# Optimization experiments

Measured on AMD Instinct MI355X. Metric: run time of the kernel, lower is better.

The kernel has to match this reference:

```python
"""Hybrid decoder layer stack (parallel head groups, Hymba-style integration).

Each layer computes:
  h = RMSNorm(x)
  z = h @ W_in                  single combined projection, columns = [pool | q | k | v]
  A = causal multi-scale pooling mixer on the pool columns (4 channel groups, windows 2/4/8/16)
  B = causal dilated sliding-window attention (8 heads, partial rotary), each head mixing the
      (window, dilation) branches (128,1), (512,4), (2048,16) by their softmax denominators
  x = x + concat(A, B) @ W_out
  x = x + CrossAttn(RMSNorm(x), RMSNorm(mem))            4 heads over 256 memory tokens
  x = x + PEER(RMSNorm(x))                               product-key single-neuron experts
and a final RMSNorm.

Inputs: x (BATCH, SEQ, D_MODEL) f32, mem (BATCH, 256, D_MODEL) f32, positions (BATCH, SEQ) int32,
per-layer parameters stacked on a leading DEPTH axis.
Output: (BATCH, SEQ, D_MODEL).
"""
import jax, jax.numpy as jnp
from jax import lax

D_MODEL = 2048
BATCH = 4
SEQ = 4096
DEPTH = 1

MEM_LEN = 256
POOL_WIDTH = 1024
POOL_WINDOWS = (2, 4, 8, 16)
POOL_GROUPS = len(POOL_WINDOWS)
POOL_GROUP = POOL_WIDTH // POOL_GROUPS
ATTN_HEADS = 8
HEAD_DIM = 128
ATTN_WIDTH = ATTN_HEADS * HEAD_DIM
MIX_WIDTH = POOL_WIDTH + ATTN_WIDTH
IN_COLS = POOL_WIDTH + 3 * ATTN_WIDTH
DILATED_PAIRS = ((128, 1), (512, 4), (2048, 16))
BLOCK = 128
ROPE_THETA = 500000.0
ROPE_DIM = HEAD_DIM // 4
CROSS_HEADS = 4
CROSS_HEAD_DIM = 128
CROSS_WIDTH = CROSS_HEADS * CROSS_HEAD_DIM
PEER_KEYS = 128
PEER_EXPERTS = PEER_KEYS * PEER_KEYS
PEER_HEADS = 8
PEER_QUERY_DIM = 256
PEER_HALF = PEER_QUERY_DIM // 2
PEER_TOPK = 16
PEER_TOKEN_BLOCK = 128
EPS = 1e-6


def rmsnorm(x, g):
    xf = x.astype(jnp.float32)
    y = xf * lax.rsqrt(jnp.mean(xf * xf, axis=-1, keepdims=True) + EPS)
    return (y * g.astype(jnp.float32)).astype(x.dtype)


def rope_partial(t, positions):
    half = ROPE_DIM // 2
    inv = ROPE_THETA ** (-jnp.arange(0, ROPE_DIM, 2, dtype=jnp.float32) / ROPE_DIM)
    ang = positions.astype(jnp.float32)[..., None] * inv
    cos = jnp.cos(ang)[:, :, None, :]
    sin = jnp.sin(ang)[:, :, None, :]
    tr = t[..., :ROPE_DIM].astype(jnp.float32)
    x1, x2 = tr[..., :half], tr[..., half:]
    rot = jnp.concatenate([x1 * cos - x2 * sin, x2 * cos + x1 * sin], axis=-1)
    return jnp.concatenate([rot.astype(t.dtype), t[..., ROPE_DIM:]], axis=-1)


def causal_pool_mixer(p, w_pool, pool_scale):
    B, S, _ = p.shape
    pg = p.reshape(B, S, POOL_GROUPS, POOL_GROUP)
    c = jnp.cumsum(pg.astype(jnp.float32), axis=1)
    t = jnp.arange(S)
    pooled = []
    for g, w in enumerate(POOL_WINDOWS):
        cg = c[:, :, g]
        prev = jnp.pad(cg, ((0, 0), (w, 0), (0, 0)))[:, :S]
        cnt = jnp.minimum(t + 1, w).astype(jnp.float32)[None, :, None]
        pooled.append((cg - prev) / cnt)
    mixed = (jnp.stack(pooled, axis=2) - pg.astype(jnp.float32)).astype(p.dtype)
    y = jnp.einsum('bsgc,gce->bsge', mixed, w_pool) * pool_scale
    return y.reshape(B, S, POOL_WIDTH)


def dilated_branch(q, k, v, window, dilation):
    B, S, H, Dh = q.shape
    L = S // dilation
    w_sub = window // dilation
    nb = -(-L // BLOCK)
    Lp = nb * BLOCK

    def to_sub(t):
        t = t.reshape(B, L, dilation, H, Dh).transpose(0, 2, 3, 1, 4).reshape(B * dilation, H, L, Dh)
        t = jnp.pad(t, ((0, 0), (0, 0), (0, Lp - L), (0, 0)))
        return t.reshape(B * dilation, H, nb, BLOCK, Dh)

    def with_prev(t):
        prev = jnp.pad(t, ((0, 0), (0, 0), (1, 0), (0, 0), (0, 0)))[:, :, :nb]
        return jnp.concatenate([prev, t], axis=3)

    qs = to_sub(q)
    kk = with_prev(to_sub(k))
    vv = with_prev(to_sub(v))
    s = jnp.einsum('ghnqd,ghnkd->ghnqk', qs, kk).astype(jnp.float32)
    ql = jnp.arange(BLOCK)[:, None]
    kl = jnp.arange(2 * BLOCK)[None, :]
    dist = ql + BLOCK - kl
    key_idx = jnp.arange(nb)[:, None, None] * BLOCK - BLOCK + kl[None]
    mask = (dist >= 0) & (dist <= w_sub) & (key_idx >= 0)
    s = jnp.where(mask, s, -jnp.inf)
    m = jnp.max(s, axis=-1, keepdims=True)
    pe = jnp.exp(s - m)
    l = jnp.sum(pe, axis=-1, keepdims=True)
    o = jnp.einsum('ghnqk,ghnkd->ghnqd', pe, vv.astype(jnp.float32)) / l
    lse = (m + jnp.log(l))[..., 0]
    o = o.reshape(B, dilation, H, Lp, Dh)[:, :, :, :L].transpose(0, 3, 1, 2, 4).reshape(B, S, H, Dh)
    lse = lse.reshape(B, dilation, H, Lp)[..., :L].transpose(0, 3, 1, 2).reshape(B, S, H)
    return o, lse


def dilated_attention(q, k, v):
    outs, lses = [], []
    for window, dilation in DILATED_PAIRS:
        o, lse = dilated_branch(q, k, v, window, dilation)
        outs.append(o)
        lses.append(lse)
    wts = jax.nn.softmax(jnp.stack(lses, axis=-1), axis=-1)
    o = sum(wts[..., i, None] * outs[i] for i in range(len(outs)))
    return o.astype(q.dtype)


def memory_cross_attention(h, memn, w_cq, w_ck, w_cv, w_co):
    B, S, _ = h.shape
    M = memn.shape[1]
    q = (h @ w_cq).reshape(B, S, CROSS_HEADS, CROSS_HEAD_DIM) * (CROSS_HEAD_DIM ** -0.5)
    k = (memn @ w_ck).reshape(B, M, CROSS_HEADS, CROSS_HEAD_DIM)
    v = (memn @ w_cv).reshape(B, M, CROSS_HEADS, CROSS_HEAD_DIM)
    s = jnp.einsum('bshd,bmhd->bhsm', q, k).astype(jnp.float32)
    p = jax.nn.softmax(s, axis=-1).astype(v.dtype)
    o = jnp.einsum('bhsm,bmhd->bshd', p, v).reshape(B, S, CROSS_WIDTH)
    return o @ w_co


def peer_ffn(h, w_pq, sub_keys_1, sub_keys_2, w_u, w_v):
    B, S, D = h.shape
    T = B * S
    hf = h.reshape(T, D)
    q = (hf @ w_pq).reshape(T, PEER_HEADS, 2, PEER_HALF)
    s1 = jnp.einsum('thd,kd->thk', q[:, :, 0], sub_keys_1).astype(jnp.float32)
    s2 = jnp.einsum('thd,kd->thk', q[:, :, 1], sub_keys_2).astype(jnp.float32)
    v1, i1 = lax.top_k(s1, PEER_TOPK)
    v2, i2 = lax.top_k(s2, PEER_TOPK)
    cand = (v1[..., :, None] + v2[..., None, :]).reshape(T, PEER_HEADS, PEER_TOPK * PEER_TOPK)
    sc, ci = lax.top_k(cand, PEER_TOPK)
    e1 = jnp.take_along_axis(i1, ci // PEER_TOPK, axis=-1)
    e2 = jnp.take_along_axis(i2, ci % PEER_TOPK, axis=-1)
    experts = e1 * PEER_KEYS + e2
    gates = jax.nn.softmax(sc, axis=-1).astype(h.dtype)
    nblk = T // PEER_TOKEN_BLOCK
    idx = experts.reshape(nblk, PEER_TOKEN_BLOCK, PEER_HEADS * PEER_TOPK)
    gts = gates.reshape(nblk, PEER_TOKEN_BLOCK, PEER_HEADS * PEER_TOPK)

    def expert_block(args):
        hb, ib, gb = args
        u = jnp.take(w_u, ib, axis=0)
        a = jnp.einsum('td,tkd->tk', hb, u)
        c = gb * jax.nn.gelu(a)
        vv = jnp.take(w_v, ib, axis=0)
        return jnp.einsum('tk,tkd->td', c, vv)

    y = lax.map(expert_block, (hf.reshape(nblk, PEER_TOKEN_BLOCK, D), idx, gts))
    return y.reshape(B, S, D)


def setup_inputs(seed: int = 0) -> dict:
    key = jax.random.key(seed)
    ks = jax.random.split(key, 24)
    f32 = jnp.float32

    def nrm(k, shape, scale):
        return jax.random.normal(k, shape, f32) * scale

    def gain(k, shape):
        return 1.0 + 0.02 * jax.random.normal(k, shape, f32)

    offset = jax.random.randint(ks[2], (BATCH, 1), 0, 1024, dtype=jnp.int32)
    positions = offset + jnp.arange(SEQ, dtype=jnp.int32)[None, :]
    return {
        "x": nrm(ks[0], (BATCH, SEQ, D_MODEL), 1.0),
        "mem": nrm(ks[1], (BATCH, MEM_LEN, D_MODEL), 1.0),
        "positions": positions,
        "g_mix": gain(ks[3], (DEPTH, D_MODEL)),
        "w_in": nrm(ks[4], (DEPTH, D_MODEL, IN_COLS), D_MODEL ** -0.5),
        "w_pool": nrm(ks[5], (DEPTH, POOL_GROUPS, POOL_GROUP, POOL_GROUP), POOL_GROUP ** -0.5),
        "pool_scale": 1.0 + 0.1 * jax.random.normal(ks[6], (DEPTH, POOL_GROUPS, POOL_GROUP), f32),
        "w_out": nrm(ks[7], (DEPTH, MIX_WIDTH, D_MODEL), MIX_WIDTH ** -0.5),
        "g_cross": gain(ks[8], (DEPTH, D_MODEL)),
        "g_mem": gain(ks[9], (DEPTH, D_MODEL)),
        "w_cq": nrm(ks[10], (DEPTH, D_MODEL, CROSS_WIDTH), D_MODEL ** -0.5),
        "w_ck": nrm(ks[11], (DEPTH, D_MODEL, CROSS_WIDTH), D_MODEL ** -0.5),
        "w_cv": nrm(ks[12], (DEPTH, D_MODEL, CROSS_WIDTH), D_MODEL ** -0.5),
        "w_co": nrm(ks[13], (DEPTH, CROSS_WIDTH, D_MODEL), CROSS_WIDTH ** -0.5),
        "g_ffn": gain(ks[14], (DEPTH, D_MODEL)),
        "w_pq": nrm(ks[15], (DEPTH, D_MODEL, PEER_HEADS * PEER_QUERY_DIM), D_MODEL ** -0.5),
        "sub_keys_1": nrm(ks[16], (DEPTH, PEER_KEYS, PEER_HALF), PEER_HALF ** -0.5),
        "sub_keys_2": nrm(ks[17], (DEPTH, PEER_KEYS, PEER_HALF), PEER_HALF ** -0.5),
        "w_u": nrm(ks[18], (DEPTH, PEER_EXPERTS, D_MODEL), D_MODEL ** -0.5),
        "w_v": nrm(ks[19], (DEPTH, PEER_EXPERTS, D_MODEL), (PEER_HEADS * PEER_TOPK) ** -0.5),
        "g_final": gain(ks[20], (D_MODEL,)),
    }


def reference(x, mem, positions, g_mix, w_in, w_pool, pool_scale, w_out, g_cross, g_mem,
              w_cq, w_ck, w_cv, w_co, g_ffn, w_pq, sub_keys_1, sub_keys_2, w_u, w_v, g_final):
    B, S, _ = x.shape
    for i in range(DEPTH):
        h = rmsnorm(x, g_mix[i])
        z = h @ w_in[i]
        p = z[..., :POOL_WIDTH]
        q = z[..., POOL_WIDTH:POOL_WIDTH + ATTN_WIDTH].reshape(B, S, ATTN_HEADS, HEAD_DIM)
        k = z[..., POOL_WIDTH + ATTN_WIDTH:POOL_WIDTH + 2 * ATTN_WIDTH].reshape(B, S, ATTN_HEADS, HEAD_DIM)
        v = z[..., POOL_WIDTH + 2 * ATTN_WIDTH:].reshape(B, S, ATTN_HEADS, HEAD_DIM)
        pool_out = causal_pool_mixer(p, w_pool[i], pool_scale[i])
        q = rope_partial(q, positions) * (HEAD_DIM ** -0.5)
        k = rope_partial(k, positions)
        attn_out = dilated_attention(q, k, v).reshape(B, S, ATTN_WIDTH)
        x = x + jnp.concatenate([pool_out, attn_out], axis=-1) @ w_out[i]
        memn = rmsnorm(mem, g_mem[i])
        x = x + memory_cross_attention(rmsnorm(x, g_cross[i]), memn, w_cq[i], w_ck[i], w_cv[i], w_co[i])
        x = x + peer_ffn(rmsnorm(x, g_ffn[i]), w_pq[i], sub_keys_1[i], sub_keys_2[i], w_u[i], w_v[i])
    return rmsnorm(x, g_final)
```

## Files before the change

kernel.hip:

```cpp
#include <hip/hip_runtime.h>
#include <hip/hip_cooperative_groups.h>
#include <stdint.h>
#include <stdio.h>
namespace cg = cooperative_groups;

#ifndef ABL
#define ABL 0
#endif
#ifndef DUP_MASK
#define DUP_MASK 0
#endif
#ifndef MULTI_LAUNCH
#define MULTI_LAUNCH 0
#endif

#define DI __device__ __forceinline__
typedef unsigned short bfr;
using bf16x8 = __attribute__((ext_vector_type(8))) short;
using s16x4  = __attribute__((ext_vector_type(4))) short;
using f32x4  = __attribute__((ext_vector_type(4))) float;
using u32x4  = __attribute__((ext_vector_type(4))) unsigned;
using u32x2  = __attribute__((ext_vector_type(2))) unsigned;
using bf2    = __attribute__((ext_vector_type(2))) __bf16;
using f32x2  = __attribute__((ext_vector_type(2))) float;
using v6u    = __attribute__((ext_vector_type(6))) unsigned;
using v16f   = __attribute__((ext_vector_type(16))) float;
using v32f   = __attribute__((ext_vector_type(32))) float;

constexpr int T_TOK = 16384;
constexpr int NTHREADS = 512;
constexpr int SMEM_BYTES = 151552;
constexpr int NPHASE = 13;

struct Params {
  const float *x, *mem; const int* pos;
  const float *g_mix, *w_in, *w_pool, *pool_scale, *w_out, *g_cross, *g_mem, *w_cq, *w_ck, *w_cv, *w_co, *g_ffn, *w_pq,
              *sk1f, *sk2f, *w_u, *w_v, *g_final;
  float* out;
  bfr *wInT, *wPoolT, *wOutT, *wCqT, *wCkT, *wCvT, *wCoT, *wPqT, *sk1, *sk2;
  unsigned char *wU8, *wV8; float *su, *sv;
  bfr *hbuf, *memn, *kc, *vc;
  bfr *pbuf, *qbuf, *kbuf, *vbuf, *mixed, *ob; float* lse;
  float* xres; bfr *pq, *qc, *oc; int* idx; float* gates;
  unsigned* bar;
  float *rowss1, *rowss2; bfr* x2b;
};

DI unsigned pack2(float a, float b) { bf2 p; p[0] = (__bf16)a; p[1] = (__bf16)b; return __builtin_bit_cast(unsigned, p); }
DI float bflo(unsigned u) { return __uint_as_float(u << 16); }
DI float bfhi(unsigned u) { return __uint_as_float(u & 0xffff0000u); }
DI float wave_sum(float v) {
#pragma unroll
  for (int o = 32; o >= 1; o >>= 1) v += __shfl_xor(v, o);
  return v;
}
DI f32x4 mfma16(bf16x8 a, bf16x8 b, f32x4 c) { return __builtin_amdgcn_mfma_f32_16x16x32_bf16(a, b, c, 0, 0, 0); }
DI s16x4 tr_read(const char* p) {
  return __builtin_amdgcn_ds_read_tr16_b64_v4i16((s16x4 __attribute__((address_space(3)))*)(p));
}

DI void gemm_main(const bfr* __restrict__ A, int lda, const bfr* __restrict__ Bt, int ldb, int K, char* smem,
                  f32x4 (&acc)[4][4]) {
  const int tid = threadIdx.x, lane = tid & 63, wid = tid >> 6, wm = wid >> 1, wn = wid & 1, fr = lane & 15, fq = lane >> 4;
  const int lrow = tid >> 3, lc = tid & 7;
  const int sw = ((lc ^ (lrow & 7)) << 4);
  u32x4 ra[4], rb[2];
  const bfr* ga = A + (size_t)lrow * lda + lc * 8;
  const bfr* gb = Bt + (size_t)lrow * ldb + lc * 8;
#pragma unroll
  for (int m = 0; m < 4; ++m)
#pragma unroll
    for (int n = 0; n < 4; ++n) acc[m][n] = f32x4{0.f, 0.f, 0.f, 0.f};
  const int nk = K >> 6;
#pragma unroll
  for (int i = 0; i < 4; ++i) ra[i] = *(const u32x4*)(ga + (size_t)(64 * i) * lda);
#pragma unroll
  for (int i = 0; i < 2; ++i) rb[i] = *(const u32x4*)(gb + (size_t)(64 * i) * ldb);
  __syncthreads();
#pragma unroll
  for (int i = 0; i < 4; ++i) *(u32x4*)(smem + (lrow + 64 * i) * 128 + sw) = ra[i];
#pragma unroll
  for (int i = 0; i < 2; ++i) *(u32x4*)(smem + 32768 + (lrow + 64 * i) * 128 + sw) = rb[i];
  __syncthreads();
  for (int kt = 0; kt < nk; ++kt) {
    const char* cur = smem + (kt & 1) * 49152;
    char* nxt = smem + ((kt + 1) & 1) * 49152;
    const bool more = (kt + 1 < nk);
    if (more) {
#pragma unroll
      for (int i = 0; i < 4; ++i) ra[i] = *(const u32x4*)(ga + (size_t)(64 * i) * lda + (kt + 1) * 64);
#pragma unroll
      for (int i = 0; i < 2; ++i) rb[i] = *(const u32x4*)(gb + (size_t)(64 * i) * ldb + (kt + 1) * 64);
    }
#pragma unroll
    for (int kk = 0; kk < 2; ++kk) {
      bf16x8 af[4], bf[4];
      const int co = (((kk * 4 + fq) ^ (fr & 7)) << 4);
#pragma unroll
      for (int m = 0; m < 4; ++m) af[m] = *(const bf16x8*)(cur + (wm * 64 + m * 16 + fr) * 128 + co);
#pragma unroll
      for (int n = 0; n < 4; ++n) bf[n] = *(const bf16x8*)(cur + 32768 + (wn * 64 + n * 16 + fr) * 128 + co);
#pragma unroll
      for (int m = 0; m < 4; ++m)
#pragma unroll
        for (int n = 0; n < 4; ++n) acc[m][n] = mfma16(bf[n], af[m], acc[m][n]);
    }
    if (more) {
#pragma unroll
      for (int i = 0; i < 4; ++i) *(u32x4*)(nxt + (lrow + 64 * i) * 128 + sw) = ra[i];
#pragma unroll
      for (int i = 0; i < 2; ++i) *(u32x4*)(nxt + 32768 + (lrow + 64 * i) * 128 + sw) = rb[i];
    }
    __syncthreads();
  }
}

DI void tile_map(int id, int MT, int NT, int& mt, int& nt) {
  if ((NT & 7) == 0 && (MT & 31) == 0) {
    const int round = id >> 8, local = id & 255, xcd = local & 7, j = local >> 3, mtl = j & 3, ntl = j >> 2;
    const int MR = MT >> 5;
    const int mr = round % MR, nr = round / MR;
    mt = mr * 32 + xcd * 4 + mtl;
    nt = nr * 8 + ntl;
  } else {
    mt = id % MT;
    nt = id / MT;
  }
}


#define LAS __attribute__((address_space(3)))
namespace g8 {
constexpr int BM = 256, BK = 64, HALF = 128, HTB = HALF * BK * 2, NXCD = 8, WGM = 8;
DI int lds_byte(int r, int c) { const int st = (r >> 4) * 2 + (c >> 5), rr = r & 15, cc = c & 31, ob = rr * 64 + cc * 2; return st * 1024 + (ob ^ (((ob >> 9) & 1) << 5)); }
DI void stage_rc(int b, int& R, int& C) { const int st = b / 1024, sb = b % 1024, swz = sb ^ (((sb >> 9) & 1) << 5); R = (st >> 1) * 16 + swz / 64; C = (st & 1) * 32 + (swz % 64) / 2; }
struct Order {
  int nM, nN, nwg, G, c;
  DI void init(int M, int N, int G_, int c_) { nM = M / BM; nN = N / BM; nwg = nM * nN; G = G_; c = c_; }
  DI bool next(int i, int& pm, int& pn) const {
    const long L = (long)i * G + c; if (L >= nwg) return false;
    int wgid = (int)L; { const int q = nwg / NXCD, r = nwg % NXCD, xcd = wgid % NXCD, off = wgid / NXCD; wgid = (xcd < r ? xcd * (q + 1) : r * (q + 1) + (xcd - r) * q) + off; }
    const int nig = WGM * nN, gid = wgid / nig, fm = gid * WGM, gsz = (nM - fm) < WGM ? (nM - fm) : WGM;
    pm = fm + ((wgid % nig) % gsz); pn = (wgid % nig) / gsz; return true;
  }
};
}

template <class Epi>
DI void gemm8(LAS unsigned char* lds, const bfr* A, int lda, const bfr* Bt, int M, int N, int K, int G, int c, const Epi& E, int a_pn_bytes = 0) {
  using namespace g8;
  const int tid = threadIdx.x, wid = __builtin_amdgcn_readfirstlane(tid >> 6), lane = tid & 63, wr = wid >> 2, wc = wid & 3, fr = lane & 15, fq = lane >> 4;
  const int nt = K / BK;
  Order S; S.init(M, N, G, c);
  unsigned voffA[2], voffB[2];
#pragma unroll
  for (int i = 0; i < 2; ++i) { int R, C; stage_rc(tid * 16 + i * 8192, R, C); voffA[i] = (unsigned)(R * lda + C) * 2u; voffB[i] = (unsigned)(R * K + C) * 2u; }
  const size_t kstep = (size_t)(BK * 2);
  const size_t hstepA = (size_t)HALF * lda * 2, hstepB = (size_t)HALF * K * 2;
  const size_t tstepA = 2 * hstepA, tstepB = 2 * hstepB;
  const unsigned ldsw = (unsigned)wid * 1024u;
  const int aoff = lds_byte(wr * 64 + fr, fq * 8), boff = lds_byte(wc * 32 + fr, fq * 8);
#define G8_SA(b, h) (((b) * 2 + (h)) * HTB)
#define G8_SB(b, h) ((4 + (b) * 2 + (h)) * HTB)
#define G8_STAGE(bufoff, gbase, voff) do { _Pragma("unroll") for (int _i = 0; _i < 2; ++_i) \
    __builtin_amdgcn_global_load_lds((const unsigned*)((const char*)(gbase) + (voff)[_i]), (LAS unsigned*)(lds + (bufoff) + ldsw + _i * 8192), 16, 0, 0); } while (0)
#define G8_LDA(dst, b, h) do { _Pragma("unroll") for (int m = 0; m < 4; ++m) _Pragma("unroll") for (int k = 0; k < 2; ++k) dst[m][k] = *(const LAS bf16x8*)(lds + G8_SA(b, h) + aoff + m * 2048 + k * 1024); } while (0)
#define G8_LDB(dst, b, h) do { _Pragma("unroll") for (int n = 0; n < 2; ++n) _Pragma("unroll") for (int k = 0; k < 2; ++k) dst[n][k] = *(const LAS bf16x8*)(lds + G8_SB(b, h) + boff + n * 2048 + k * 1024); } while (0)
#define G8_MMA(ai, bj, At, Btf) do { __builtin_amdgcn_s_setprio(1); _Pragma("unroll") for (int m = 0; m < 4; ++m) _Pragma("unroll") for (int n = 0; n < 2; ++n) _Pragma("unroll") for (int k = 0; k < 2; ++k) \
    acc[ai][bj][m][n] = __builtin_amdgcn_mfma_f32_16x16x32_bf16(Btf[n][k], At[m][k], acc[ai][bj][m][n], 0, 0, 0); __builtin_amdgcn_s_setprio(0); } while (0)
#define G8_WAIT_V(n) asm volatile("s_waitcnt vmcnt(" #n ")" ::: "memory")
#define G8_WAIT_L(n) asm volatile("s_waitcnt lgkmcnt(" #n ")" ::: "memory")
#define G8_BAR __builtin_amdgcn_s_barrier()
#define G8_SCHED __builtin_amdgcn_sched_barrier(0)
  int cpm, cpn, npm = 0, npn = 0, ui = 0;
  if (!S.next(0, cpm, cpn)) return;
  f32x4 acc[2][2][4][2];
#pragma unroll
  for (int a = 0; a < 2; ++a)
#pragma unroll
    for (int b = 0; b < 2; ++b)
#pragma unroll
      for (int m = 0; m < 4; ++m)
#pragma unroll
        for (int n = 0; n < 2; ++n) acc[a][b][m][n] = f32x4{0.f, 0.f, 0.f, 0.f};
  bf16x8 At[4][2], B0[2][2], B1[2][2];
  const char* cA = (const char*)A + (size_t)cpm * tstepA + (size_t)cpn * a_pn_bytes; const char* cB = (const char*)Bt + (size_t)cpn * tstepB;
  G8_STAGE(G8_SB(0, 0), cB, voffB); G8_STAGE(G8_SA(0, 0), cA, voffA); G8_STAGE(G8_SB(0, 1), cB + hstepB, voffB); G8_STAGE(G8_SA(0, 1), cA + hstepA, voffA);
  if (wr == 1) G8_BAR;
  G8_WAIT_V(4); G8_BAR;
  G8_STAGE(G8_SB(1, 0), cB + kstep, voffB); G8_STAGE(G8_SA(1, 0), cA + kstep, voffA); G8_STAGE(G8_SB(1, 1), cB + hstepB + kstep, voffB);
  G8_WAIT_V(6); G8_BAR;
  for (;;) {
    const bool has_next = S.next(ui + 1, npm, npn);
    const char* nA = has_next ? (const char*)A + (size_t)npm * tstepA + (size_t)npn * a_pn_bytes : cA; const char* nB = has_next ? (const char*)Bt + (size_t)npn * tstepB : cB;
    for (int t = 0; t < nt; t += 2) {
      const bool last = (t == nt - 2);
      const char* a1 = cA + (size_t)(t + 1) * kstep;
      const char* a2 = last ? nA : cA + (size_t)(t + 2) * kstep; const char* b2 = last ? nB : cB + (size_t)(t + 2) * kstep;
      const char* a3 = a2 + kstep; const char* b3 = b2 + kstep;
      G8_LDB(B0, 0, 0); G8_SCHED; G8_LDA(At, 0, 0); G8_STAGE(G8_SA(1, 1), a1 + hstepA, voffA);
      G8_WAIT_L(8); G8_BAR; G8_WAIT_L(0); G8_MMA(0, 0, At, B0); G8_BAR; G8_SCHED;
      G8_LDB(B1, 0, 1); G8_STAGE(G8_SB(0, 0), b2, voffB);
      G8_BAR; G8_WAIT_L(0); G8_MMA(0, 1, At, B1); G8_BAR;
      G8_LDA(At, 0, 1); G8_STAGE(G8_SA(0, 0), a2, voffA);
      G8_BAR; G8_WAIT_L(0); G8_MMA(1, 0, At, B0); G8_BAR; G8_SCHED;
      G8_STAGE(G8_SB(0, 1), b2 + hstepB, voffB);
      G8_WAIT_V(6); G8_BAR; G8_MMA(1, 1, At, B1); G8_BAR;
      G8_LDB(B0, 1, 0); G8_SCHED; G8_LDA(At, 1, 0); G8_STAGE(G8_SA(0, 1), a2 + hstepA, voffA);
      G8_WAIT_L(8); G8_BAR; G8_WAIT_L(0); G8_MMA(0, 0, At, B0); G8_BAR; G8_SCHED;
      G8_LDB(B1, 1, 1); G8_STAGE(G8_SB(1, 0), b3, voffB);
      G8_BAR; G8_WAIT_L(0); G8_MMA(0, 1, At, B1); G8_BAR;
      G8_LDA(At, 1, 1); G8_STAGE(G8_SA(1, 0), a3, voffA);
      G8_BAR; G8_WAIT_L(0); G8_MMA(1, 0, At, B0); G8_BAR; G8_SCHED;
      G8_STAGE(G8_SB(1, 1), b3 + hstepB, voffB);
      G8_WAIT_V(6); G8_BAR; G8_MMA(1, 1, At, B1); G8_BAR;
    }
    E(acc, cpm, cpn, wr, wc, fr, fq);
    if (!has_next) break;
#pragma unroll
    for (int a = 0; a < 2; ++a)
#pragma unroll
      for (int b = 0; b < 2; ++b)
#pragma unroll
        for (int m = 0; m < 4; ++m)
#pragma unroll
          for (int n = 0; n < 2; ++n) acc[a][b][m][n] = f32x4{0.f, 0.f, 0.f, 0.f};
    cpm = npm; cpn = npn; cA = nA; cB = nB; ++ui;
  }
  G8_WAIT_V(0);
  if (wr == 0) G8_BAR;
  G8_BAR;
#undef G8_SA
#undef G8_SB
#undef G8_STAGE
#undef G8_LDA
#undef G8_LDB
#undef G8_MMA
#undef G8_WAIT_V
#undef G8_WAIT_L
#undef G8_BAR
#undef G8_SCHED
}
#define G8_FOREACH(acc, pm, pn, wr, wc, fr, fq, ai, bj, m, n, row, col) \
  _Pragma("unroll") for (int ai = 0; ai < 2; ++ai) _Pragma("unroll") for (int m = 0; m < 4; ++m) \
  _Pragma("unroll") for (int bj = 0; bj < 2; ++bj) _Pragma("unroll") for (int n = 0; n < 2; ++n) \
    if (const int row = 256 * (pm) + 128 * ai + 64 * (wr) + 16 * m + (fr); true) if (const int col = 256 * (pn) + 128 * bj + 32 * (wc) + 16 * n + 4 * (fq); true)
typedef f32x4 Acc8[2][2][4][2];

template <bool BANDED, class StoreF>
DI void attn_core(const bfr* __restrict__ Qb, int qstride, int q0, const bfr* __restrict__ Kb, const bfr* __restrict__ Vb,
                  int kvstride, int key0, char* smem, StoreF store, float& m_out, float& l_out) {
  const int tid = threadIdx.x, lane = tid & 63, w = tid >> 6, fr = lane & 15, fq = lane >> 4;
  char* sK = smem;
  char* sV = smem + 65536;
  __syncthreads();
#pragma unroll 1
  for (int rr = 0; rr < 2; ++rr) {
    u32x4 kr[4], vr[4];
#pragma unroll
    for (int i = 0; i < 4; ++i) {
      const int id = tid + (rr * 4 + i) * 512, key = id >> 4, c = id & 15, lk = key0 + key;
      kr[i] = u32x4{0u, 0u, 0u, 0u};
      vr[i] = u32x4{0u, 0u, 0u, 0u};
      if (lk >= 0) {
        kr[i] = *(const u32x4*)(Kb + (long)lk * kvstride + c * 8);
        vr[i] = *(const u32x4*)(Vb + (long)lk * kvstride + c * 8);
      }
    }
#pragma unroll
    for (int i = 0; i < 4; ++i) {
      const int id = tid + (rr * 4 + i) * 512, key = id >> 4, c = id & 15;
      *(u32x4*)(sK + key * 256 + ((c ^ (key & 15)) << 4)) = kr[i];
      *(u32x4*)(sV + key * 288 + c * 16) = vr[i];
    }
  }
  bf16x8 qf[4];
  {
    const bfr* qrow = Qb + (long)(q0 + w * 16 + fr) * qstride;
#pragma unroll
    for (int kk = 0; kk < 4; ++kk) qf[kk] = *(const bf16x8*)(qrow + kk * 32 + fq * 8);
  }
  __syncthreads();
  constexpr int NT = BANDED ? 10 : 16;
  const int t0 = BANDED ? (w & ~1) : 0;
  f32x4 s[NT];
#pragma unroll
  for (int j = 0; j < NT; ++j) {
    f32x4 a = f32x4{0.f, 0.f, 0.f, 0.f};
    const int key = (t0 + j) * 16 + fr;
#pragma unroll
    for (int kk = 0; kk < 4; ++kk) {
      const bf16x8 kf = *(const bf16x8*)(sK + key * 256 + (((kk * 4 + fq) ^ fr) << 4));
      a = mfma16(kf, qf[kk], a);
    }
    s[j] = a;
  }
  const float L2E = 1.4426950408889634f;
  const float NINF = -__builtin_inff();
  float mx = NINF;
  const int lq = q0 + w * 16 + fr;
#pragma unroll
  for (int j = 0; j < NT; ++j)
#pragma unroll
    for (int i = 0; i < 4; ++i) {
      float v = s[j][i] * L2E;
      if (BANDED) {
        const int lk = key0 + (t0 + j) * 16 + fq * 4 + i;
        const int dist = lq - lk;
        const bool ok = (lk >= 0) && (dist >= 0) && (dist <= 128);
        v = ok ? v : NINF;
      }
      s[j][i] = v;
      mx = fmaxf(mx, v);
    }
  mx = fmaxf(mx, __shfl_xor(mx, 16));
  mx = fmaxf(mx, __shfl_xor(mx, 32));
  float l = 0.f;
#pragma unroll
  for (int j = 0; j < NT; ++j)
#pragma unroll
    for (int i = 0; i < 4; ++i) {
      const float p = __builtin_amdgcn_exp2f(s[j][i] - mx);
      s[j][i] = p;
      l += p;
    }
  l += __shfl_xor(l, 16);
  l += __shfl_xor(l, 32);
  bf16x8 pf[NT / 2];
#pragma unroll
  for (int c = 0; c < NT / 2; ++c) {
    u32x4 t;
    t[0] = pack2(s[2 * c][0], s[2 * c][1]);
    t[1] = pack2(s[2 * c][2], s[2 * c][3]);
    t[2] = pack2(s[2 * c + 1][0], s[2 * c + 1][1]);
    t[3] = pack2(s[2 * c + 1][2], s[2 * c + 1][3]);
    pf[c] = __builtin_bit_cast(bf16x8, t);
  }
  const int q4 = (lane & 15) >> 2, p4 = lane & 3;
  m_out = mx;
  l_out = l;
#pragma unroll 2
  for (int dt = 0; dt < 8; ++dt) {
    f32x4 a = f32x4{0.f, 0.f, 0.f, 0.f};
#pragma unroll
    for (int c = 0; c < NT / 2; ++c) {
      const int kb = (t0 + 2 * c) * 16;
      const s16x4 lo = tr_read(sV + (kb + fq * 4 + q4) * 288 + (dt * 16 + p4 * 4) * 2);
      const s16x4 hi = tr_read(sV + (kb + 16 + fq * 4 + q4) * 288 + (dt * 16 + p4 * 4) * 2);
      const bf16x8 vf = __builtin_shufflevector(lo, hi, 0, 1, 2, 3, 4, 5, 6, 7);
      a = mfma16(vf, pf[c], a);
    }
    store(dt, a, l);
  }
}

DI int f2sort(float f) { int b = __float_as_int(f); return b ^ ((b >> 31) & 0x7fffffff); }
DI float sort2f(int s) { int b = s ^ ((s >> 31) & 0x7fffffff); return __int_as_float(b); }
DI void topk_insert(int (&lst)[16], int key) {
#pragma unroll
  for (int j = 0; j < 16; ++j) {
    const int hi = max(lst[j], key);
    key = min(lst[j], key);
    lst[j] = hi;
  }
}

template <int O, int N>
DI void bfly(float (&p)[64], int lane) {
  const bool up = (lane & O) != 0;
#pragma unroll
  for (int i = 0; i < N / 2; ++i) {
    const float keep = up ? p[i + N / 2] : p[i];
    const float send = up ? p[i] : p[i + N / 2];
    p[i] = keep + __shfl_xor(send, O);
  }
  if constexpr (O > 1) bfly<O / 2, N / 2>(p, lane);
}

DI void rms_row_to_bf16(const float* __restrict__ x, const float* __restrict__ g, bfr* __restrict__ out, int lane) {
  float4 v[8];
  float ss = 0.f;
#pragma unroll
  for (int j = 0; j < 8; ++j) {
    v[j] = *(const float4*)(x + j * 256 + lane * 4);
    ss += v[j].x * v[j].x + v[j].y * v[j].y + v[j].z * v[j].z + v[j].w * v[j].w;
  }
  ss = wave_sum(ss);
  const float rs = rsqrtf(ss * (1.f / 2048.f) + 1e-6f);
#pragma unroll
  for (int j = 0; j < 8; ++j) {
    const float4 gg = *(const float4*)(g + j * 256 + lane * 4);
    u32x2 o;
    o[0] = pack2(v[j].x * rs * gg.x, v[j].y * rs * gg.y);
    o[1] = pack2(v[j].z * rs * gg.z, v[j].w * rs * gg.w);
    *(u32x2*)(out + j * 256 + lane * 4) = o;
  }
}

DI void transpose_tile(const float* __restrict__ W, int K, int N, int k0, int n0, bfr* __restrict__ Wt, float* tile, const float* colscale, const float* rowscale) {
  __syncthreads();
  {
    const int r = threadIdx.x >> 4, c4 = threadIdx.x & 15;
#pragma unroll
    for (int i = 0; i < 2; ++i) {
      const int k = r + 32 * i;
      const float4 v = *(const float4*)(W + (size_t)(k0 + k) * N + n0 + c4 * 4);
      tile[k * 65 + c4 * 4 + 0] = v.x;
      tile[k * 65 + c4 * 4 + 1] = v.y;
      tile[k * 65 + c4 * 4 + 2] = v.z;
      tile[k * 65 + c4 * 4 + 3] = v.w;
    }
  }
  __syncthreads();
  {
    const int n = threadIdx.x >> 3, kc = threadIdx.x & 7;
    u32x4 o;
    const float csv = colscale ? colscale[n0 + n] : 1.0f;
#pragma unroll
    for (int j = 0; j < 4; ++j) {
      const float r0 = rowscale ? rowscale[k0 + kc * 8 + 2 * j] : 1.0f, r1 = rowscale ? rowscale[k0 + kc * 8 + 2 * j + 1] : 1.0f;
      o[j] = pack2(tile[(kc * 8 + 2 * j) * 65 + n] * csv * r0, tile[(kc * 8 + 2 * j + 1) * 65 + n] * csv * r1);
    }
    *(u32x4*)(Wt + (size_t)(n0 + n) * K + k0 + kc * 8) = o;
  }
}

DI void convert_f32_bf16(const float* __restrict__ src, bfr* __restrict__ dst, long n8) {
  for (long i = (long)blockIdx.x * NTHREADS + threadIdx.x; i < n8; i += (long)gridDim.x * NTHREADS) {
    const float4 a = *(const float4*)(src + i * 8);
    const float4 b = *(const float4*)(src + i * 8 + 4);
    u32x4 o;
    o[0] = pack2(a.x, a.y); o[1] = pack2(a.z, a.w); o[2] = pack2(b.x, b.y); o[3] = pack2(b.z, b.w);
    *(u32x4*)(dst + i * 8) = o;
  }
}

DI void phase_prep(const Params& p, char* smem) {
  const int lane = threadIdx.x & 63, wid = threadIdx.x >> 6;
  for (int r = blockIdx.x * 8 + wid; r < T_TOK + 1024; r += gridDim.x * 8) {
    if (r < T_TOK) rms_row_to_bf16(p.x + (size_t)r * 2048, p.g_mix, p.hbuf + (size_t)r * 2048, lane);
    else rms_row_to_bf16(p.mem + (size_t)(r - T_TOK) * 2048, p.g_mem, p.memn + (size_t)(r - T_TOK) * 2048, lane);
  }
  float* tile = (float*)smem;
  for (int id0 = blockIdx.x; id0 < 5184; id0 += gridDim.x) {
    int id = id0;
    const float* W; bfr* Wt; int K, N; const float* cs = nullptr; const float* rsc = nullptr;
    if (id < 2048) { W = p.w_in; Wt = p.wInT; K = 2048; N = 4096; }
    else if ((id -= 2048) < 1024) { W = p.w_out; Wt = p.wOutT; K = 2048; N = 2048; }
    else if ((id -= 1024) < 1024) { W = p.w_pq; Wt = p.wPqT; K = 2048; N = 2048; rsc = p.g_ffn; }
    else if ((id -= 1024) < 256) { W = p.w_cq; Wt = p.wCqT; K = 2048; N = 512; rsc = p.g_cross; }
    else if ((id -= 256) < 256) { W = p.w_ck; Wt = p.wCkT; K = 2048; N = 512; }
    else if ((id -= 256) < 256) { W = p.w_cv; Wt = p.wCvT; K = 2048; N = 512; }
    else if ((id -= 256) < 256) { W = p.w_co; Wt = p.wCoT; K = 512; N = 2048; }
    else { id -= 256; const int g = id >> 4; id &= 15; W = p.w_pool + g * 65536; Wt = p.wPoolT + g * 65536; K = 256; N = 256; cs = p.pool_scale + g * 256; }
    const int ntn = N >> 6;
    const int kt = id / ntn, nt = id % ntn;
    transpose_tile(W, K, N, kt * 64, nt * 64, Wt, tile, cs, rsc);
  }
  for (int i = blockIdx.x * NTHREADS + threadIdx.x; i < T_TOK; i += gridDim.x * NTHREADS) { p.rowss1[i] = 0.f; p.rowss2[i] = 0.f; }
  convert_f32_bf16(p.sk1f, p.sk1, 128 * 128 / 8);
  convert_f32_bf16(p.sk2f, p.sk2, 128 * 128 / 8);
  for (int r = blockIdx.x * 8 + wid; r < 2 * 16384; r += gridDim.x * 8) {
    const bool isv = r >= 16384;
    const int rr = isv ? r - 16384 : r;
    const float* src = (isv ? p.w_v : p.w_u) + (size_t)rr * 2048;
    float4 v[8];
    float amax = 0.f;
#pragma unroll
    for (int j = 0; j < 2; ++j)
#pragma unroll
      for (int q = 0; q < 4; ++q) {
        v[j * 4 + q] = *(const float4*)(src + j * 1024 + lane * 16 + q * 4);
        if (!isv) {
          const float4 gg = *(const float4*)(p.g_ffn + j * 1024 + lane * 16 + q * 4);
          v[j * 4 + q].x *= gg.x; v[j * 4 + q].y *= gg.y; v[j * 4 + q].z *= gg.z; v[j * 4 + q].w *= gg.w;
        }
        const float4 t = v[j * 4 + q];
        amax = fmaxf(amax, fmaxf(fmaxf(fabsf(t.x), fabsf(t.y)), fmaxf(fabsf(t.z), fabsf(t.w))));
      }
#pragma unroll
    for (int o = 32; o >= 1; o >>= 1) amax = fmaxf(amax, __shfl_xor(amax, o));
    {
      const float inv = amax > 0.f ? 6.0f / amax : 0.f;
      if (lane == 0) (isv ? p.sv : p.su)[rr] = amax * (1.f / 6.0f);
      u32x4 o4;
#pragma unroll
      for (int c = 0; c < 4; ++c) {
        const float4 t0 = v[2 * c], t1 = v[2 * c + 1];
        unsigned w = 0;
        w = __builtin_amdgcn_cvt_scalef32_pk_fp4_f32(w, t0.x * inv, t0.y * inv, 1.0f, 0);
        w = __builtin_amdgcn_cvt_scalef32_pk_fp4_f32(w, t0.z * inv, t0.w * inv, 1.0f, 1);
        w = __builtin_amdgcn_cvt_scalef32_pk_fp4_f32(w, t1.x * inv, t1.y * inv, 1.0f, 2);
        w = __builtin_amdgcn_cvt_scalef32_pk_fp4_f32(w, t1.z * inv, t1.w * inv, 1.0f, 3);
        o4[c] = w;
      }
      *(u32x4*)((isv ? p.wV8 : p.wU8) + (size_t)rr * 1024 + lane * 16) = o4;
    }
  }
}

DI void phase_inproj(const Params& p, char* smem) {
  auto epi = [&](const Acc8& acc0, int pm, int pn, int wr, int wc, int fr, int fq) {
    const int region = pn >> 2;
    if (region == 0) {
      G8_FOREACH(acc0, pm, pn, wr, wc, fr, fq, ai, bj, m, n, row, col) {
        const f32x4 v = acc0[ai][bj][m][n];
        u32x2 o; o[0] = pack2(v[0], v[1]); o[1] = pack2(v[2], v[3]);
        *(u32x2*)(p.pbuf + (size_t)row * 1024 + col) = o;
      }
    } else {
      bfr* dst = (region == 1) ? p.qbuf : (region == 2 ? p.kbuf : p.vbuf);
      const float scale = (region == 1) ? 0.08838834764831845f : 1.0f;
      const bool rope = (region != 3) && (wc == 0);
#pragma unroll
      for (int ai = 0; ai < 2; ++ai)
#pragma unroll
        for (int m = 0; m < 4; ++m) {
          const int row = 256 * pm + 128 * ai + 64 * wr + 16 * m + fr;
          const int b = row >> 12, t = row & 4095;
          float sn[4], cs[4];
          if (rope) {
            const float posf = (float)p.pos[row];
#pragma unroll
            for (int i = 0; i < 4; ++i) {
              const int j = fq * 4 + i;
              const float inv = exp2f(-(float)j * (18.931568569324174f / 16.0f));
              sincosf(posf * inv, &sn[i], &cs[i]);
            }
          }
#pragma unroll
          for (int bj = 0; bj < 2; ++bj) {
            const int h = (pn & 3) * 2 + bj;
            f32x4 v0 = acc0[ai][bj][m][0], v1 = acc0[ai][bj][m][1];
            if (rope) {
#pragma unroll
              for (int i = 0; i < 4; ++i) {
                const float x1 = v0[i], x2 = v1[i];
                v0[i] = x1 * cs[i] - x2 * sn[i];
                v1[i] = x2 * cs[i] + x1 * sn[i];
              }
            }
            bfr* drow = dst + ((size_t)((b * 8 + h) * 4096 + t)) * 128 + 32 * wc + 4 * fq;
            u32x2 o0, o1;
            o0[0] = pack2(v0[0] * scale, v0[1] * scale); o0[1] = pack2(v0[2] * scale, v0[3] * scale);
            o1[0] = pack2(v1[0] * scale, v1[1] * scale); o1[1] = pack2(v1[2] * scale, v1[3] * scale);
            *(u32x2*)(drow) = o0;
            *(u32x2*)(drow + 16) = o1;
          }
        }
    }
  };
  gemm8((LAS unsigned char*)smem, p.hbuf, 2048, p.wInT, T_TOK, 4096, 2048, gridDim.x, blockIdx.x, epi);
}

DI void phase_mix_attn(const Params& p, char* smem) {
  const int tid = threadIdx.x, lane = tid & 63, w = tid >> 6, fr = lane & 15, fq = lane >> 4;
  for (int id = blockIdx.x; id < 3072 + 256; id += gridDim.x) {
    if (id < 3072) {
      const int br = id >> 10, rem = id & 1023;
      const int dl = (br == 0) ? 1 : (br == 1 ? 4 : 16);
      const int nblk = 32 / dl;
      const int bh = rem >> 5, rn = rem & 31;
      const int r = rn / nblk, nb = rn % nblk;
      const int l0 = nb * 128;
      const size_t base = (size_t)bh * 4096 * 128 + (size_t)r * 128;
      float mx, l;
      const int b = bh >> 3, h = bh & 7;
      const int tt = b * 4096 + (l0 + w * 16 + fr) * dl + r;
      bfr* dst = p.ob + (size_t)br * T_TOK * 1024 + (size_t)tt * 1024 + h * 128 + fq * 4;
      attn_core<true>(p.qbuf + base, dl * 128, l0, p.kbuf + base, p.vbuf + base, dl * 128, l0 - 128, smem,
                      [&](int dt, f32x4 a, float lsum) {
                        const float il = 1.f / lsum;
                        u32x2 v; v[0] = pack2(a[0] * il, a[1] * il); v[1] = pack2(a[2] * il, a[3] * il);
                        *(u32x2*)(dst + dt * 16) = v;
                      }, mx, l);
      if (fq == 0) p.lse[(size_t)br * T_TOK * 8 + (size_t)tt * 8 + h] = mx + __builtin_amdgcn_logf(l);
    } else {
      const int ci = id - 3072;
      const int sub = tid >> 7, cgp = tid & 127;
      const int wdw = 2 << (cgp >> 5);
      const int t0 = ci * 64 + sub * 16, tin0 = t0 & 4095;
      const bfr* pb = p.pbuf + cgp * 8;
      float sum[8];
#pragma unroll
      for (int e = 0; e < 8; ++e) sum[e] = 0.f;
      for (int j = 1; j < wdw; ++j) {
        if (tin0 - j >= 0) {
          const u32x4 v = *(const u32x4*)(pb + (size_t)(t0 - j) * 1024);
#pragma unroll
          for (int e = 0; e < 4; ++e) { sum[2 * e] += bflo(v[e]); sum[2 * e + 1] += bfhi(v[e]); }
        }
      }
      for (int s = 0; s < 16; ++s) {
        const int t = t0 + s, tin = tin0 + s;
        const u32x4 v = *(const u32x4*)(pb + (size_t)t * 1024);
        float cur[8];
#pragma unroll
        for (int e = 0; e < 4; ++e) { cur[2 * e] = bflo(v[e]); cur[2 * e + 1] = bfhi(v[e]); }
        const float ic = 1.f / (float)min(tin + 1, wdw);
        u32x4 ov;
#pragma unroll
        for (int e = 0; e < 8; ++e) sum[e] += cur[e];
#pragma unroll
        for (int e = 0; e < 4; ++e) ov[e] = pack2(sum[2 * e] * ic - cur[2 * e], sum[2 * e + 1] * ic - cur[2 * e + 1]);
        *(u32x4*)(p.mixed + (size_t)t * 1024 + cgp * 8) = ov;
        if (tin - wdw + 1 >= 0) {
          const u32x4 u = *(const u32x4*)(pb + (size_t)(t - wdw + 1) * 1024);
#pragma unroll
          for (int e = 0; e < 4; ++e) { sum[2 * e] -= bflo(u[e]); sum[2 * e + 1] -= bfhi(u[e]); }
        }
      }
    }
  }
}

DI void phase_pool_combine(const Params& p, char* smem) {
  const int tid = threadIdx.x;
  {
    auto epi = [&](const Acc8& acc0, int pm, int pn, int wr, int wc, int fr, int fq) {
      G8_FOREACH(acc0, pm, pn, wr, wc, fr, fq, ai, bj, m, n, row, col) {
        const f32x4 v = acc0[ai][bj][m][n];
        u32x2 o; o[0] = pack2(v[0], v[1]); o[1] = pack2(v[2], v[3]);
        *(u32x2*)(p.hbuf + (size_t)row * 2048 + col) = o;
      }
    };
    gemm8((LAS unsigned char*)smem, p.mixed, 1024, p.wPoolT, T_TOK, 1024, 256, gridDim.x, blockIdx.x, epi, 512);
  }
  for (long i = (long)blockIdx.x * NTHREADS + tid; i < (long)T_TOK * 8 * 16; i += (long)gridDim.x * NTHREADS) {
    const int dc = (int)(i & 15), h = (int)((i >> 4) & 7);
    const long tt = i >> 7;
    const float l0 = p.lse[tt * 8 + h], l1 = p.lse[(size_t)T_TOK * 8 + tt * 8 + h], l2 = p.lse[(size_t)2 * T_TOK * 8 + tt * 8 + h];
    const float mx = fmaxf(l0, fmaxf(l1, l2));
    float w0 = __builtin_amdgcn_exp2f(l0 - mx), w1 = __builtin_amdgcn_exp2f(l1 - mx), w2 = __builtin_amdgcn_exp2f(l2 - mx);
    const float inv = 1.f / (w0 + w1 + w2);
    w0 *= inv; w1 *= inv; w2 *= inv;
    if (ABL == 3) { w0 = 0.f; w1 = 0.f; w2 = 0.f; }
    const size_t off = (size_t)tt * 1024 + h * 128 + dc * 8;
    const u32x4 a = *(const u32x4*)(p.ob + off);
    const u32x4 b = *(const u32x4*)(p.ob + (size_t)T_TOK * 1024 + off);
    const u32x4 c = *(const u32x4*)(p.ob + (size_t)2 * T_TOK * 1024 + off);
    u32x4 o;
#pragma unroll
    for (int e = 0; e < 4; ++e)
      o[e] = pack2(w0 * bflo(a[e]) + w1 * bflo(b[e]) + w2 * bflo(c[e]), w0 * bfhi(a[e]) + w1 * bfhi(b[e]) + w2 * bfhi(c[e]));
    *(u32x4*)(p.hbuf + (size_t)tt * 2048 + 1024 + h * 128 + dc * 8) = o;
  }
}

DI void phase_gemm_resid(const bfr* A, int lda, const bfr* Bt, int K, const float* resid, float* xout, bfr* xb, float* rowss, char* smem) {
  auto epi = [&](const Acc8& acc0, int pm, int pn, int wr, int wc, int fr, int fq) {
#pragma unroll
    for (int ai = 0; ai < 2; ++ai)
#pragma unroll
      for (int m = 0; m < 4; ++m) {
        const int row = 256 * pm + 128 * ai + 64 * wr + 16 * m + fr;
        float ss = 0.f;
#pragma unroll
        for (int bj = 0; bj < 2; ++bj)
#pragma unroll
          for (int n = 0; n < 2; ++n) {
            const int col = 256 * pn + 128 * bj + 32 * wc + 16 * n + 4 * fq;
            const f32x4 v = acc0[ai][bj][m][n];
            const float4 r = *(const float4*)(resid + (size_t)row * 2048 + col);
            float4 o; o.x = r.x + v[0]; o.y = r.y + v[1]; o.z = r.z + v[2]; o.w = r.w + v[3];
            *(float4*)(xout + (size_t)row * 2048 + col) = o;
            u32x2 ob; ob[0] = pack2(o.x, o.y); ob[1] = pack2(o.z, o.w);
            *(u32x2*)(xb + (size_t)row * 2048 + col) = ob;
            ss += o.x * o.x + o.y * o.y + o.z * o.z + o.w * o.w;
          }
        ss += __shfl_xor(ss, 16);
        ss += __shfl_xor(ss, 32);
        if (fq == 0) atomicAdd(rowss + row, ss);
      }
  };
  gemm8((LAS unsigned char*)smem, A, lda, Bt, T_TOK, 2048, K, gridDim.x, blockIdx.x, epi);
}

DI void phase_rms(const float* xin, const float* g, bfr* out) {
  const int lane = threadIdx.x & 63, wid = threadIdx.x >> 6;
  for (int r = blockIdx.x * 8 + wid; r < T_TOK; r += gridDim.x * 8)
    rms_row_to_bf16(xin + (size_t)r * 2048, g, out + (size_t)r * 2048, lane);
}

DI void phase_gemm_pq(const Params& p, char* smem) {
  auto epi = [&](const Acc8& acc0, int pm, int pn, int wr, int wc, int fr, int fq) {
    G8_FOREACH(acc0, pm, pn, wr, wc, fr, fq, ai, bj, m, n, row, col) {
      const f32x4 v = acc0[ai][bj][m][n];
      const float rs = rsqrtf(p.rowss2[row] * (1.f / 2048.f) + 1e-6f);
      u32x2 o; o[0] = pack2(v[0] * rs, v[1] * rs); o[1] = pack2(v[2] * rs, v[3] * rs);
      *(u32x2*)(p.pq + (size_t)row * 2048 + col) = o;
    }
  };
  gemm8((LAS unsigned char*)smem, p.hbuf, 2048, p.wPqT, T_TOK, 2048, 2048, gridDim.x, blockIdx.x, epi);
}
DI void phase_cross_proj(const Params& p, char* smem) {
  const int half = gridDim.x >> 1;
  if ((int)blockIdx.x < half) {
    auto epi = [&](const Acc8& acc0, int pm, int pn, int wr, int wc, int fr, int fq) {
      G8_FOREACH(acc0, pm, pn, wr, wc, fr, fq, ai, bj, m, n, row, col) {
        const f32x4 v = acc0[ai][bj][m][n];
        const float scale = 0.08838834764831845f * rsqrtf(p.rowss1[row] * (1.f / 2048.f) + 1e-6f);
        u32x2 o; o[0] = pack2(v[0] * scale, v[1] * scale); o[1] = pack2(v[2] * scale, v[3] * scale);
        *(u32x2*)(p.qc + (size_t)row * 512 + col) = o;
      }
    };
    gemm8((LAS unsigned char*)smem, p.x2b, 2048, p.wCqT, T_TOK, 512, 2048, half, blockIdx.x, epi);
  } else if ((int)blockIdx.x < half + 16) {
    auto epi = [&](const Acc8& acc0, int pm, int pn, int wr, int wc, int fr, int fq) {
      G8_FOREACH(acc0, pm, pn, wr, wc, fr, fq, ai, bj, m, n, row, col) {
        const f32x4 v = acc0[ai][bj][m][n];
        bfr* dst = (col < 512) ? p.kc : p.vc;
        const int cc = col & 511, hh = cc >> 7, d = cc & 127, bb = row >> 8, mm = row & 255;
        u32x2 o; o[0] = pack2(v[0], v[1]); o[1] = pack2(v[2], v[3]);
        *(u32x2*)(dst + ((size_t)((bb * 4 + hh) * 256 + mm)) * 128 + d) = o;
      }
    };
    gemm8((LAS unsigned char*)smem, p.memn, 2048, p.wCkT, 1024, 1024, 2048, 16, blockIdx.x - half, epi);
  }
}

DI void phase_cross_attn(const Params& p, char* smem) {
  const int tid = threadIdx.x, lane = tid & 63, w = tid >> 6, fr = lane & 15, fq = lane >> 4;
  for (int id = blockIdx.x; id < 512; id += gridDim.x) {
    const int b = id >> 7, h = (id >> 5) & 3, qt = id & 31;
    float mx, l;
    const size_t kvb = (size_t)(b * 4 + h) * 256 * 128;
    bfr* dst = p.oc + (size_t)(b * 4096 + qt * 128 + w * 16 + fr) * 512 + h * 128 + fq * 4;
    attn_core<false>(p.qc + (size_t)b * 4096 * 512 + h * 128, 512, qt * 128, p.kc + kvb, p.vc + kvb, 128, 0, smem,
                     [&](int dt, f32x4 a, float lsum) {
                       const float il = 1.f / lsum;
                       u32x2 v; v[0] = pack2(a[0] * il, a[1] * il); v[1] = pack2(a[2] * il, a[3] * il);
                       *(u32x2*)(dst + dt * 16) = v;
                     }, mx, l);
  }
}

template <unsigned AMASK>
DI void route_cands(int (&top)[16], const float (&v1)[16], const float (&v2)[16]) {
#pragma unroll
  for (int a = 0; a < 16; ++a)
#pragma unroll
    for (int b = 0; b < 16; ++b)
      if (((AMASK >> a) & 1u) && (a + 1) * (b + 1) <= 16) topk_insert(top, (f2sort(v1[a] + v2[b]) & ~0xFF) | (a * 16 + b));
}
DI void bitonic_sort16_desc(int (&mg)[16]) {
#pragma unroll
  for (int st = 8; st >= 1; st >>= 1)
#pragma unroll
    for (int i = 0; i < 16; ++i)
      if ((i & st) == 0) { const int hi = max(mg[i], mg[i + st]), lo = min(mg[i], mg[i + st]); mg[i] = hi; mg[i + st] = lo; }
}
DI void phase_peer_route(const Params& p, char* smem) {
  const int tid = threadIdx.x, lane = tid & 63, w = tid >> 6, fr = lane & 15, fq = lane >> 4;
  char* sSK = smem;
  float* scores = (float*)(smem + 65536);
  int* lists = (int*)(smem + 65536 + 67584);
  int* tops = (int*)(smem + 65536);
  constexpr unsigned AM0 = (1u << 0) | (1u << 3) | (1u << 5) | (1u << 8) | (1u << 9) | (1u << 10) | (1u << 11);
  __syncthreads();
#pragma unroll
  for (int i = 0; i < 8; ++i) {
    const int id = tid + i * 512, key = id >> 4, c = id & 15;
    const bfr* src = (key < 128 ? p.sk1 : p.sk2) + (key & 127) * 128 + c * 8;
    *(u32x4*)(sSK + key * 256 + ((c ^ (key & 15)) << 4)) = *(const u32x4*)src;
  }
  for (int id = blockIdx.x; id < 2048; id += gridDim.x) {
    const int tt = id >> 3, h = id & 7;
    const int tok0 = tt * 64;
    __syncthreads();
    {
      const int tg = w & 3, hf = w >> 2;
      const bfr* arow = p.pq + (size_t)(tok0 + tg * 16 + fr) * 2048 + h * 256 + hf * 128;
      bf16x8 af[4];
#pragma unroll
      for (int kk = 0; kk < 4; ++kk) af[kk] = *(const bf16x8*)(arow + kk * 32 + fq * 8);
#pragma unroll
      for (int nt = 0; nt < 8; ++nt) {
        f32x4 a = f32x4{0.f, 0.f, 0.f, 0.f};
        const int key = hf * 128 + nt * 16 + fr;
#pragma unroll
        for (int kk = 0; kk < 4; ++kk) {
          const bf16x8 bfg = *(const bf16x8*)(sSK + key * 256 + (((kk * 4 + fq) ^ fr) << 4));
          a = mfma16(af[kk], bfg, a);
        }
#pragma unroll
        for (int i = 0; i < 4; ++i) scores[(hf * 64 + tg * 16 + fq * 4 + i) * 132 + nt * 16 + fr] = a[i];
      }
    }
    __syncthreads();
    {
      const int row = tid >> 2, part = tid & 3;
      int lst[16];
#pragma unroll
      for (int j = 0; j < 16; ++j) lst[j] = (int)0x80000000;
      const float* srow = scores + row * 132 + part * 32;
#pragma unroll 2
      for (int k4 = 0; k4 < 8; ++k4) {
        const float4 v = *(const float4*)(srow + k4 * 4);
        const int kb = part * 32 + k4 * 4;
        topk_insert(lst, (f2sort(v.x) & ~0x7F) | (kb + 0));
        topk_insert(lst, (f2sort(v.y) & ~0x7F) | (kb + 1));
        topk_insert(lst, (f2sort(v.z) & ~0x7F) | (kb + 2));
        topk_insert(lst, (f2sort(v.w) & ~0x7F) | (kb + 3));
      }
      int mg[16];
#pragma unroll
      for (int i = 0; i < 16; ++i) mg[i] = max(lst[i], __shfl_xor(lst[15 - i], 1));
      bitonic_sort16_desc(mg);
#pragma unroll
      for (int i = 0; i < 16; ++i) lst[i] = max(mg[i], __shfl_xor(mg[15 - i], 2));
      bitonic_sort16_desc(lst);
      if (part == 0) {
#pragma unroll
        for (int j4 = 0; j4 < 4; ++j4) {
          int4 t; t.x = lst[j4 * 4]; t.y = lst[j4 * 4 + 1]; t.z = lst[j4 * 4 + 2]; t.w = lst[j4 * 4 + 3];
          *(int4*)(lists + row * 16 + j4 * 4) = t;
        }
      }
    }
    __syncthreads();
    int top[16];
#pragma unroll
    for (int j = 0; j < 16; ++j) top[j] = (int)0x80000000;
    const int tokl = tid & 63;
    if (tid < 128) {
      float v1[16], v2[16];
#pragma unroll
      for (int j4 = 0; j4 < 4; ++j4) {
        const int4 t1 = *(const int4*)(lists + tokl * 16 + j4 * 4);
        const int4 t2 = *(const int4*)(lists + (64 + tokl) * 16 + j4 * 4);
        v1[j4 * 4] = sort2f(t1.x & ~0x7F); v1[j4 * 4 + 1] = sort2f(t1.y & ~0x7F); v1[j4 * 4 + 2] = sort2f(t1.z & ~0x7F); v1[j4 * 4 + 3] = sort2f(t1.w & ~0x7F);
        v2[j4 * 4] = sort2f(t2.x & ~0x7F); v2[j4 * 4 + 1] = sort2f(t2.y & ~0x7F); v2[j4 * 4 + 2] = sort2f(t2.z & ~0x7F); v2[j4 * 4 + 3] = sort2f(t2.w & ~0x7F);
      }
      if (tid < 64) {
        route_cands<AM0>(top, v1, v2);
      } else {
        route_cands<(~AM0) & 0xFFFFu>(top, v1, v2);
#pragma unroll
        for (int j4 = 0; j4 < 4; ++j4) {
          int4 t; t.x = top[j4 * 4]; t.y = top[j4 * 4 + 1]; t.z = top[j4 * 4 + 2]; t.w = top[j4 * 4 + 3];
          *(int4*)(tops + tokl * 16 + j4 * 4) = t;
        }
      }
    }
    __syncthreads();
    if (tid < 64) {
      int fin[16];
#pragma unroll
      for (int j4 = 0; j4 < 4; ++j4) {
        const int4 t = *(const int4*)(tops + tid * 16 + (3 - j4) * 4);
        fin[j4 * 4 + 0] = max(top[j4 * 4 + 0], t.w);
        fin[j4 * 4 + 1] = max(top[j4 * 4 + 1], t.z);
        fin[j4 * 4 + 2] = max(top[j4 * 4 + 2], t.y);
        fin[j4 * 4 + 3] = max(top[j4 * 4 + 3], t.x);
      }
      int ex[16];
      float val[16];
      float mxv = -3.0e38f;
#pragma unroll
      for (int j = 0; j < 16; ++j) {
        const int code = fin[j] & 0xFF;
        const int i1 = lists[tid * 16 + (code >> 4)] & 0x7F;
        const int i2 = lists[(64 + tid) * 16 + (code & 15)] & 0x7F;
        ex[j] = i1 * 128 + i2;
        val[j] = sort2f(fin[j] & ~0xFF);
        mxv = fmaxf(mxv, val[j]);
      }
      float sum = 0.f;
      float ev[16];
#pragma unroll
      for (int j = 0; j < 16; ++j) { ev[j] = __expf(val[j] - mxv); sum += ev[j]; }
      const float inv = 1.f / sum;
      const size_t ob = (size_t)(tok0 + tid) * 128 + h * 16;
#pragma unroll
      for (int j4 = 0; j4 < 4; ++j4) {
        int4 iv; iv.x = ex[j4 * 4]; iv.y = ex[j4 * 4 + 1]; iv.z = ex[j4 * 4 + 2]; iv.w = ex[j4 * 4 + 3];
        float4 gv; gv.x = ev[j4 * 4] * inv; gv.y = ev[j4 * 4 + 1] * inv; gv.z = ev[j4 * 4 + 2] * inv; gv.w = ev[j4 * 4 + 3] * inv;
        *(int4*)(p.idx + ob + j4 * 4) = iv;
        *(float4*)(p.gates + ob + j4 * 4) = gv;
      }
    }
  }
}

DI float gelu_tanh(float a) {
  const float u = 0.7978845608028654f * (a + 0.044715f * a * a * a);
  return 0.5f * a * (1.f + tanhf(u));
}

#define SB() __builtin_amdgcn_sched_barrier(0)
DI void peer_load8u(u32x4 (&bufa)[8], const unsigned char* tbl, int idxv, int g, int lane) {
#pragma unroll
  for (int k = 0; k < 8; ++k) {
    const int e = __builtin_amdgcn_readlane(idxv, g * 8 + k);
    bufa[k] = *(const u32x4*)(tbl + (size_t)e * 1024 + lane * 16);
  }
}
DI float peer_dot8(const u32x4 (&bufa)[8], const f32x2 (&hp)[16], int lane) {
  float part[8];
#pragma unroll
  for (int k = 0; k < 8; ++k) {
    const u32x4 u = bufa[k];
    f32x2 a2 = f32x2{0.f, 0.f};
#pragma unroll
    for (int c = 0; c < 4; ++c) {
      const unsigned uu = u[c];
      a2 += __builtin_amdgcn_cvt_scalef32_pk_f32_fp4(uu, 1.0f, 0) * hp[c * 4 + 0];
      a2 += __builtin_amdgcn_cvt_scalef32_pk_f32_fp4(uu, 1.0f, 1) * hp[c * 4 + 1];
      a2 += __builtin_amdgcn_cvt_scalef32_pk_f32_fp4(uu, 1.0f, 2) * hp[c * 4 + 2];
      a2 += __builtin_amdgcn_cvt_scalef32_pk_f32_fp4(uu, 1.0f, 3) * hp[c * 4 + 3];
    }
    part[k] = a2[0] + a2[1];
  }
  const bool up4 = (lane & 4) != 0, up2 = (lane & 2) != 0, up1 = (lane & 1) != 0;
  float q[4];
#pragma unroll
  for (int i = 0; i < 4; ++i) {
    const float keep = up4 ? part[i + 4] : part[i];
    const float send = up4 ? part[i] : part[i + 4];
    q[i] = keep + __shfl_xor(send, 4);
  }
  float r[2];
#pragma unroll
  for (int i = 0; i < 2; ++i) {
    const float keep = up2 ? q[i + 2] : q[i];
    const float send = up2 ? q[i] : q[i + 2];
    r[i] = keep + __shfl_xor(send, 2);
  }
  float v = (up1 ? r[1] : r[0]) + __shfl_xor(up1 ? r[0] : r[1], 1);
  v += __shfl_xor(v, 8);
  v += __shfl_xor(v, 16);
  v += __shfl_xor(v, 32);
  return v;
}
DI void peer_acc8(const u32x4 (&bufa)[8], f32x2 (&ys)[16], float cval, int g) {
#pragma unroll
  for (int k = 0; k < 8; ++k) {
    const float ck = __builtin_bit_cast(float, __builtin_amdgcn_readlane(__builtin_bit_cast(int, cval), g * 8 + k));
    const u32x4 u = bufa[k];
#pragma unroll
    for (int c = 0; c < 4; ++c) {
      const unsigned uu = u[c];
      ys[c * 4 + 0] += __builtin_amdgcn_cvt_scalef32_pk_f32_fp4(uu, 1.0f, 0) * ck;
      ys[c * 4 + 1] += __builtin_amdgcn_cvt_scalef32_pk_f32_fp4(uu, 1.0f, 1) * ck;
      ys[c * 4 + 2] += __builtin_amdgcn_cvt_scalef32_pk_f32_fp4(uu, 1.0f, 2) * ck;
      ys[c * 4 + 3] += __builtin_amdgcn_cvt_scalef32_pk_f32_fp4(uu, 1.0f, 3) * ck;
    }
  }
}

DI void phase_peer_expert(const Params& p) {
  const int lane = threadIdx.x & 63, wid = threadIdx.x >> 6;
  bool flag4;
  {
    float c1 = 1.0f, c2 = 2.0f;
    asm volatile("" : "+v"(c1), "+v"(c2));
    const unsigned w4 = __builtin_amdgcn_cvt_scalef32_pk_fp4_f32(0u, c1, c2, 1.0f, 0);
    const f32x2 r4 = __builtin_amdgcn_cvt_scalef32_pk_f32_fp4(w4, 1.0f, 0);
    flag4 = (r4[0] == 2.0f);
  }
  for (int tok = blockIdx.x * 8 + wid; tok < T_TOK; tok += gridDim.x * 8) {
    int myidx[2];
    float mygate[2];
    const float rs2 = rsqrtf(p.rowss2[tok] * (1.f / 2048.f) + 1e-6f);
#pragma unroll
    for (int half = 0; half < 2; ++half) {
      myidx[half] = p.idx[(size_t)tok * 128 + half * 64 + lane];
      mygate[half] = p.gates[(size_t)tok * 128 + half * 64 + lane];
    }
    u32x4 bufAa[8], bufBa[8];
    peer_load8u(bufAa, p.wU8, myidx[0], 0, lane);
    f32x2 hs[16];
    {
      float he[32];
#pragma unroll
      for (int j = 0; j < 2; ++j)
#pragma unroll
        for (int q = 0; q < 2; ++q) {
          const u32x4 t = *(const u32x4*)(p.hbuf + (size_t)tok * 2048 + j * 1024 + lane * 16 + q * 8);
#pragma unroll
          for (int c = 0; c < 4; ++c) { const unsigned tt = t[c]; he[j * 16 + q * 8 + c * 2] = bflo(tt); he[j * 16 + q * 8 + c * 2 + 1] = bfhi(tt); }
        }
#pragma unroll
      for (int i = 0; i < 16; ++i) {
        const float n0 = he[2 * i], n1 = he[2 * i + 1];
        hs[i] = f32x2{flag4 ? n1 : n0, flag4 ? n0 : n1};
      }
    }
    f32x2 ys[16];
#pragma unroll
    for (int e = 0; e < 16; ++e) ys[e] = f32x2{0.f, 0.f};
#pragma unroll 1
    for (int half = 0; half < 2; ++half) {
      const int idxv = half ? myidx[1] : myidx[0];
      const float gate = half ? mygate[1] : mygate[0];
      const float mysu = p.su[idxv], mysv = p.sv[idxv];
      float amine = 0.f;
#pragma unroll 1
      for (int g2 = 0; g2 < 3; ++g2) {
        peer_load8u(bufBa, p.wU8, idxv, 2 * g2 + 1, lane);
        SB();
        { const float v = peer_dot8(bufAa, hs, lane); if ((lane >> 3) == 2 * g2) amine = v; }
        SB();
        peer_load8u(bufAa, p.wU8, idxv, 2 * g2 + 2, lane);
        SB();
        { const float v = peer_dot8(bufBa, hs, lane); if ((lane >> 3) == 2 * g2 + 1) amine = v; }
        SB();
      }
      {
        peer_load8u(bufBa, p.wU8, idxv, 7, lane);
        SB();
        { const float v = peer_dot8(bufAa, hs, lane); if ((lane >> 3) == 6) amine = v; }
        SB();
        peer_load8u(bufAa, p.wV8, idxv, 0, lane);
        SB();
        { const float v = peer_dot8(bufBa, hs, lane); if ((lane >> 3) == 7) amine = v; }
        SB();
      }
      const float cval = gate * gelu_tanh(amine * mysu * rs2) * mysv;
      const int nidx = myidx[1];
#pragma unroll 1
      for (int g2 = 0; g2 < 3; ++g2) {
        peer_load8u(bufBa, p.wV8, idxv, 2 * g2 + 1, lane);
        SB();
        peer_acc8(bufAa, ys, cval, 2 * g2);
        SB();
        peer_load8u(bufAa, p.wV8, idxv, 2 * g2 + 2, lane);
        SB();
        peer_acc8(bufBa, ys, cval, 2 * g2 + 1);
        SB();
      }
      {
        peer_load8u(bufBa, p.wV8, idxv, 7, lane);
        SB();
        peer_acc8(bufAa, ys, cval, 6);
        SB();
        peer_load8u(bufAa, p.wU8, nidx, 0, lane);
        SB();
        peer_acc8(bufBa, ys, cval, 7);
        SB();
      }
    }
    float ye[32];
#pragma unroll
    for (int i = 0; i < 16; ++i) {
      ye[2 * i] = flag4 ? ys[i][1] : ys[i][0];
      ye[2 * i + 1] = flag4 ? ys[i][0] : ys[i][1];
    }
    float ss = 0.f;
#pragma unroll
    for (int j = 0; j < 2; ++j)
#pragma unroll
      for (int q = 0; q < 4; ++q) {
        const float4 a = *(const float4*)(p.xres + (size_t)tok * 2048 + j * 1024 + lane * 16 + q * 4);
        const int b0 = j * 16 + q * 4;
        ye[b0] += a.x; ye[b0 + 1] += a.y; ye[b0 + 2] += a.z; ye[b0 + 3] += a.w;
        ss += ye[b0] * ye[b0] + ye[b0 + 1] * ye[b0 + 1] + ye[b0 + 2] * ye[b0 + 2] + ye[b0 + 3] * ye[b0 + 3];
      }
    ss = wave_sum(ss);
    const float rs = rsqrtf(ss * (1.f / 2048.f) + 1e-6f);
#pragma unroll
    for (int j = 0; j < 2; ++j)
#pragma unroll
      for (int q = 0; q < 4; ++q) {
        const float4 gq = *(const float4*)(p.g_final + j * 1024 + lane * 16 + q * 4);
        const int b0 = j * 16 + q * 4;
        float4 o;
        o.x = ye[b0] * rs * gq.x; o.y = ye[b0 + 1] * rs * gq.y; o.z = ye[b0 + 2] * rs * gq.z; o.w = ye[b0 + 3] * rs * gq.w;
        *(float4*)(p.out + (size_t)tok * 2048 + j * 1024 + lane * 16 + q * 4) = o;
      }
  }
}

DI void grid_barrier(unsigned* ctr, unsigned& epoch) {
  asm volatile("s_waitcnt vmcnt(0)" ::: "memory");
  __syncthreads();
  if (threadIdx.x == 0) {
    __builtin_amdgcn_fence(__ATOMIC_RELEASE, "agent");
    asm volatile("s_waitcnt vmcnt(0)" ::: "memory");
    __hip_atomic_fetch_add(ctr, 1u, __ATOMIC_RELAXED, __HIP_MEMORY_SCOPE_AGENT);
    const unsigned target = (epoch + 1u) * gridDim.x;
    unsigned spins = 0;
    while (__hip_atomic_load(ctr, __ATOMIC_RELAXED, __HIP_MEMORY_SCOPE_AGENT) < target) {
      __builtin_amdgcn_s_sleep(1);
      if (++spins > (1u << 24)) break;
    }
    __builtin_amdgcn_fence(__ATOMIC_ACQUIRE, "agent");
    asm volatile("s_waitcnt vmcnt(0)" ::: "memory");
  }
  __syncthreads();
  epoch += 1u;
}

__global__ void __launch_bounds__(NTHREADS) mega(Params p, int phase_lo, int phase_hi) {
  __shared__ __attribute__((aligned(16))) char smem[SMEM_BYTES];
  cg::grid_group grid = cg::this_grid();
  unsigned epoch = 0;
#define PHASE(k, call) if (phase_lo <= (k) && (k) < phase_hi) { if ((k) > phase_lo) { if ((k) == 1) grid.sync(); else grid_barrier(p.bar, epoch); } call; if ((DUP_MASK >> (k)) & 1) { grid_barrier(p.bar, epoch); call; } }
  PHASE(0, phase_prep(p, smem))
  PHASE(1, phase_inproj(p, smem))
  PHASE(2, phase_mix_attn(p, smem))
  PHASE(3, phase_pool_combine(p, smem))
  PHASE(4, phase_gemm_resid(p.hbuf, 2048, p.wOutT, 2048, p.x, p.xres, p.x2b, p.rowss1, smem))
  PHASE(6, phase_cross_proj(p, smem))
  PHASE(7, phase_cross_attn(p, smem))
  if (ABL != 2) PHASE(8, phase_gemm_resid(p.oc, 512, p.wCoT, 512, p.xres, p.xres, p.hbuf, p.rowss2, smem))
  PHASE(10, phase_gemm_pq(p, smem))
  PHASE(11, phase_peer_route(p, smem))
  PHASE(12, phase_peer_expert(p))
}

extern "C" void kernel_launch(void* const* d_in, const int* in_sizes, int n_in, void* d_out, int out_size, void* d_ws,
                              size_t ws_size, hipStream_t stream) {
  Params p{};
  p.x = (const float*)d_in[0]; p.mem = (const float*)d_in[1]; p.pos = (const int*)d_in[2];
  p.g_mix = (const float*)d_in[3]; p.w_in = (const float*)d_in[4]; p.w_pool = (const float*)d_in[5];
  p.pool_scale = (const float*)d_in[6]; p.w_out = (const float*)d_in[7]; p.g_cross = (const float*)d_in[8];
  p.g_mem = (const float*)d_in[9]; p.w_cq = (const float*)d_in[10]; p.w_ck = (const float*)d_in[11];
  p.w_cv = (const float*)d_in[12]; p.w_co = (const float*)d_in[13]; p.g_ffn = (const float*)d_in[14];
  p.w_pq = (const float*)d_in[15]; p.sk1f = (const float*)d_in[16]; p.sk2f = (const float*)d_in[17];
  p.w_u = (const float*)d_in[18]; p.w_v = (const float*)d_in[19]; p.g_final = (const float*)d_in[20];
  p.out = (float*)d_out;
  char* ws = (char*)d_ws;
  size_t off = 0;
  auto take = [&](size_t bytes) { char* r = ws + off; off += (bytes + 255) & ~(size_t)255; return r; };
  const size_t MB = 1024 * 1024;
  p.wInT = (bfr*)take(16 * MB); p.wPoolT = (bfr*)take(512 * 1024); p.wOutT = (bfr*)take(8 * MB);
  p.wCqT = (bfr*)take(2 * MB); p.wCkT = (bfr*)take(2 * MB); p.wCvT = (bfr*)take(2 * MB); p.wCoT = (bfr*)take(2 * MB);
  p.wPqT = (bfr*)take(8 * MB); p.sk1 = (bfr*)take(32768); p.sk2 = (bfr*)take(32768);
  p.wU8 = (unsigned char*)take(32 * MB); p.wV8 = (unsigned char*)take(32 * MB);
  p.su = (float*)take(65536); p.sv = (float*)take(65536);
  p.memn = (bfr*)take(4 * MB); p.kc = (bfr*)take(1 * MB); p.vc = (bfr*)take(1 * MB);
  p.hbuf = (bfr*)take(64 * MB);
  p.bar = (unsigned*)take(256);
  p.rowss1 = (float*)take(65536); p.rowss2 = (float*)take(65536);
  const size_t r2 = off;
  p.qbuf = (bfr*)take(32 * MB); p.kbuf = (bfr*)take(32 * MB); p.vbuf = (bfr*)take(32 * MB);
  p.pbuf = (bfr*)take(32 * MB); p.mixed = (bfr*)take(32 * MB); p.ob = (bfr*)take(96 * MB);
  p.lse = (float*)take((size_t)3 * T_TOK * 8 * 4);
  const size_t end1 = off;
  off = r2;
  p.xres = (float*)take(128 * MB); p.pq = (bfr*)take(64 * MB); p.x2b = p.pq; p.qc = (bfr*)take(16 * MB); p.oc = (bfr*)take(16 * MB);
  p.idx = (int*)take(8 * MB); p.gates = (float*)take(8 * MB);
  const size_t end2 = off;
  const size_t need = end1 > end2 ? end1 : end2;
  if (need > ws_size) { fprintf(stderr, "workspace too small: need %zu have %zu\n", need, ws_size); return; }

  static int grid_blocks = 0;
  if (!grid_blocks) {
    int dev = 0, cus = 0, per_cu = 0;
    hipGetDevice(&dev);
    hipDeviceGetAttribute(&cus, hipDeviceAttributeMultiprocessorCount, dev);
    hipOccupancyMaxActiveBlocksPerMultiprocessor(&per_cu, mega, NTHREADS, 0);
    if (per_cu < 1) per_cu = 1;
    if (per_cu > 1) per_cu = 1;
    grid_blocks = cus * per_cu;
  }
  hipMemsetAsync(p.bar, 0, 256, stream);
#if MULTI_LAUNCH
  for (int ph = 0; ph < NPHASE; ++ph) hipLaunchKernelGGL(mega, dim3(grid_blocks), dim3(NTHREADS), 0, stream, p, ph, ph + 1);
#else
  int lo = 0, hi = NPHASE;
  void* args[] = {&p, &lo, &hi};
  hipError_t e = hipLaunchCooperativeKernel((void*)mega, dim3(grid_blocks), dim3(NTHREADS), args, 0, stream);
  if (e != hipSuccess) fprintf(stderr, "cooperative launch failed: %s (grid %d)\n", hipGetErrorString(e), grid_blocks);
#endif
}
```

Baseline: 1.961 ms.

## Add hierarchical XCD grid barrier, prefetch attention tiles, and restructure prep and residual phases

Replaces the flat grid barrier with a two-level per-XCD barrier that uses agent-scope atomics and spin timeouts. Dilated attention now prefetches the next work item's K/V/Q into registers under an XCD-aware item remap, and the attention output goes through an LDS staging buffer so stores are coalesced. The prep phase transposes weights in wider strips, normalises two rows per wave, and moves the w_u FP4 quantisation into idle blocks during cross projection. The residual stream is kept in bf16 instead of a separate f32 copy, which cuts memory traffic but loses residual precision.

```diff
diff --git a/kernel.hip b/kernel.hip
--- a/kernel.hip
+++ b/kernel.hip
@@ -247,40 +247,11 @@
     if (const int row = 256 * (pm) + 128 * ai + 64 * (wr) + 16 * m + (fr); true) if (const int col = 256 * (pn) + 128 * bj + 32 * (wc) + 16 * n + 4 * (fq); true)
 typedef f32x4 Acc8[2][2][4][2];
 
-template <bool BANDED, class StoreF>
-DI void attn_core(const bfr* __restrict__ Qb, int qstride, int q0, const bfr* __restrict__ Kb, const bfr* __restrict__ Vb,
-                  int kvstride, int key0, char* smem, StoreF store, float& m_out, float& l_out) {
+template <bool BANDED, class RowF>
+DI void attn_compute(const bf16x8 (&qf)[4], int q0, int key0, char* smem, RowF rowptr, float& m_out, float& l_out) {
   const int tid = threadIdx.x, lane = tid & 63, w = tid >> 6, fr = lane & 15, fq = lane >> 4;
   char* sK = smem;
   char* sV = smem + 65536;
-  __syncthreads();
-#pragma unroll 1
-  for (int rr = 0; rr < 2; ++rr) {
-    u32x4 kr[4], vr[4];
-#pragma unroll
-    for (int i = 0; i < 4; ++i) {
-      const int id = tid + (rr * 4 + i) * 512, key = id >> 4, c = id & 15, lk = key0 + key;
-      kr[i] = u32x4{0u, 0u, 0u, 0u};
-      vr[i] = u32x4{0u, 0u, 0u, 0u};
-      if (lk >= 0) {
-        kr[i] = *(const u32x4*)(Kb + (long)lk * kvstride + c * 8);
-        vr[i] = *(const u32x4*)(Vb + (long)lk * kvstride + c * 8);
-      }
-    }
-#pragma unroll
-    for (int i = 0; i < 4; ++i) {
-      const int id = tid + (rr * 4 + i) * 512, key = id >> 4, c = id & 15;
-      *(u32x4*)(sK + key * 256 + ((c ^ (key & 15)) << 4)) = kr[i];
-      *(u32x4*)(sV + key * 288 + c * 16) = vr[i];
-    }
-  }
-  bf16x8 qf[4];
-  {
-    const bfr* qrow = Qb + (long)(q0 + w * 16 + fr) * qstride;
-#pragma unroll
-    for (int kk = 0; kk < 4; ++kk) qf[kk] = *(const bf16x8*)(qrow + kk * 32 + fq * 8);
-  }
-  __syncthreads();
   constexpr int NT = BANDED ? 10 : 16;
   const int t0 = BANDED ? (w & ~1) : 0;
   f32x4 s[NT];
@@ -295,6 +266,7 @@
     }
     s[j] = a;
   }
+  __syncthreads();
   const float L2E = 1.4426950408889634f;
   const float NINF = -__builtin_inff();
   float mx = NINF;
@@ -339,6 +311,8 @@
   const int q4 = (lane & 15) >> 2, p4 = lane & 3;
   m_out = mx;
   l_out = l;
+  char* stage = sK + w * 4224;
+  const float il = 1.f / l;
 #pragma unroll 2
   for (int dt = 0; dt < 8; ++dt) {
     f32x4 a = f32x4{0.f, 0.f, 0.f, 0.f};
@@ -350,8 +324,55 @@
       const bf16x8 vf = __builtin_shufflevector(lo, hi, 0, 1, 2, 3, 4, 5, 6, 7);
       a = mfma16(vf, pf[c], a);
     }
-    store(dt, a, l);
-  }
+    u32x2 v; v[0] = pack2(a[0] * il, a[1] * il); v[1] = pack2(a[2] * il, a[3] * il);
+    *(u32x2*)(stage + fr * 264 + dt * 32 + fq * 8) = v;
+  }
+  __builtin_amdgcn_wave_barrier();
+  asm volatile("" ::: "memory");
+#pragma unroll
+  for (int j = 0; j < 4; ++j) {
+    const int chunk = j * 64 + lane, q = chunk >> 4, c16 = chunk & 15;
+    const u32x2 lo = *(const u32x2*)(stage + q * 264 + c16 * 16);
+    const u32x2 hi = *(const u32x2*)(stage + q * 264 + c16 * 16 + 8);
+    *(u32x4*)(rowptr(q) + c16 * 8) = u32x4{lo[0], lo[1], hi[0], hi[1]};
+  }
+}
+
+template <bool BANDED, class StoreF>
+DI void attn_core(const bfr* __restrict__ Qb, int qstride, int q0, const bfr* __restrict__ Kb, const bfr* __restrict__ Vb,
+                  int kvstride, int key0, char* smem, StoreF store, float& m_out, float& l_out) {
+  const int tid = threadIdx.x, lane = tid & 63, w = tid >> 6, fr = lane & 15, fq = lane >> 4;
+  char* sK = smem;
+  char* sV = smem + 65536;
+  __syncthreads();
+#pragma unroll 1
+  for (int rr = 0; rr < 2; ++rr) {
+    u32x4 kr[4], vr[4];
+#pragma unroll
+    for (int i = 0; i < 4; ++i) {
+      const int id = tid + (rr * 4 + i) * 512, key = id >> 4, c = id & 15, lk = key0 + key;
+      const int lkc = lk < 0 ? 0 : lk;
+      const unsigned msk = lk < 0 ? 0u : 0xffffffffu;
+      kr[i] = *(const u32x4*)(Kb + (long)lkc * kvstride + c * 8);
+      vr[i] = *(const u32x4*)(Vb + (long)lkc * kvstride + c * 8);
+      kr[i] &= u32x4{msk, msk, msk, msk};
+      vr[i] &= u32x4{msk, msk, msk, msk};
+    }
+#pragma unroll
+    for (int i = 0; i < 4; ++i) {
+      const int id = tid + (rr * 4 + i) * 512, key = id >> 4, c = id & 15;
+      *(u32x4*)(sK + key * 256 + ((c ^ (key & 15)) << 4)) = kr[i];
+      *(u32x4*)(sV + key * 288 + c * 16) = vr[i];
+    }
+  }
+  bf16x8 qf[4];
+  {
+    const bfr* qrow = Qb + (long)(q0 + w * 16 + fr) * qstride;
+#pragma unroll
+    for (int kk = 0; kk < 4; ++kk) qf[kk] = *(const bf16x8*)(qrow + kk * 32 + fq * 8);
+  }
+  __syncthreads();
+  attn_compute<BANDED>(qf, q0, key0, smem, store, m_out, l_out);
 }
 
 DI int f2sort(float f) { int b = __float_as_int(f); return b ^ ((b >> 31) & 0x7fffffff); }
@@ -377,23 +398,30 @@
   if constexpr (O > 1) bfly<O / 2, N / 2>(p, lane);
 }
 
-DI void rms_row_to_bf16(const float* __restrict__ x, const float* __restrict__ g, bfr* __restrict__ out, int lane) {
-  float4 v[8];
-  float ss = 0.f;
+DI void rms_rows2_to_bf16(const float* __restrict__ x0, const float* __restrict__ x1, const float* __restrict__ g,
+                          bfr* __restrict__ o0, bfr* __restrict__ o1, int lane) {
+  float4 v0[8], v1[8];
+#pragma unroll
+  for (int j = 0; j < 8; ++j) v0[j] = *(const float4*)(x0 + j * 256 + lane * 4);
+#pragma unroll
+  for (int j = 0; j < 8; ++j) v1[j] = *(const float4*)(x1 + j * 256 + lane * 4);
+  float s0 = 0.f, s1 = 0.f;
 #pragma unroll
   for (int j = 0; j < 8; ++j) {
-    v[j] = *(const float4*)(x + j * 256 + lane * 4);
-    ss += v[j].x * v[j].x + v[j].y * v[j].y + v[j].z * v[j].z + v[j].w * v[j].w;
-  }
-  ss = wave_sum(ss);
-  const float rs = rsqrtf(ss * (1.f / 2048.f) + 1e-6f);
+    s0 += v0[j].x * v0[j].x + v0[j].y * v0[j].y + v0[j].z * v0[j].z + v0[j].w * v0[j].w;
+    s1 += v1[j].x * v1[j].x + v1[j].y * v1[j].y + v1[j].z * v1[j].z + v1[j].w * v1[j].w;
+  }
+  s0 = wave_sum(s0);
+  s1 = wave_sum(s1);
+  const float r0 = rsqrtf(s0 * (1.f / 2048.f) + 1e-6f), r1 = rsqrtf(s1 * (1.f / 2048.f) + 1e-6f);
 #pragma unroll
   for (int j = 0; j < 8; ++j) {
     const float4 gg = *(const float4*)(g + j * 256 + lane * 4);
-    u32x2 o;
-    o[0] = pack2(v[j].x * rs * gg.x, v[j].y * rs * gg.y);
-    o[1] = pack2(v[j].z * rs * gg.z, v[j].w * rs * gg.w);
-    *(u32x2*)(out + j * 256 + lane * 4) = o;
+    u32x2 a, c;
+    a[0] = pack2(v0[j].x * r0 * gg.x, v0[j].y * r0 * gg.y); a[1] = pack2(v0[j].z * r0 * gg.z, v0[j].w * r0 * gg.w);
+    c[0] = pack2(v1[j].x * r1 * gg.x, v1[j].y * r1 * gg.y); c[1] = pack2(v1[j].z * r1 * gg.z, v1[j].w * r1 * gg.w);
+    *(u32x2*)(o0 + j * 256 + lane * 4) = a;
+    *(u32x2*)(o1 + j * 256 + lane * 4) = c;
   }
 }
 
@@ -435,68 +463,119 @@
   }
 }
 
+DI void transpose_strip(const float* __restrict__ W, int K, int N, int k0, int n0, bfr* __restrict__ Wt, float* tile,
+                        const float* colscale, const float* rowscale) {
+  const int tid = threadIdx.x;
+  __syncthreads();
+  {
+    const int c4 = tid & 63, r = tid >> 6;
+    float4 v[8];
+#pragma unroll
+    for (int i = 0; i < 8; ++i) v[i] = *(const float4*)(W + (size_t)(k0 + r + 8 * i) * N + n0 + c4 * 4);
+#pragma unroll
+    for (int i = 0; i < 8; ++i) {
+      float* t = tile + (r + 8 * i) * 257 + c4 * 4;
+      t[0] = v[i].x; t[1] = v[i].y; t[2] = v[i].z; t[3] = v[i].w;
+    }
+  }
+  __syncthreads();
+#pragma unroll
+  for (int j = 0; j < 4; ++j) {
+    const int task = tid + 512 * j, n = task >> 3, kc = task & 7;
+    const float csv = colscale ? colscale[n0 + n] : 1.0f;
+    u32x4 o;
+#pragma unroll
+    for (int e = 0; e < 4; ++e) {
+      const int k = kc * 8 + 2 * e;
+      const float r0 = rowscale ? rowscale[k0 + k] : 1.0f, r1 = rowscale ? rowscale[k0 + k + 1] : 1.0f;
+      o[e] = pack2(tile[k * 257 + n] * csv * r0, tile[(k + 1) * 257 + n] * csv * r1);
+    }
+    *(u32x4*)(Wt + (size_t)(n0 + n) * K + k0 + kc * 8) = o;
+  }
+}
+
+template <bool isv>
+DI void quant_rows_fp4(const Params& p, int worker, int nworkers, int lane) {
+  const float* tbl = isv ? p.w_v : p.w_u;
+  float* scl = isv ? p.sv : p.su;
+  unsigned char* out8 = isv ? p.wV8 : p.wU8;
+  float4 gg[8];
+  if (!isv) {
+#pragma unroll
+    for (int j = 0; j < 2; ++j)
+#pragma unroll
+      for (int q = 0; q < 4; ++q) gg[j * 4 + q] = *(const float4*)(p.g_ffn + j * 1024 + lane * 16 + q * 4);
+  }
+  auto finish = [&](float4 (&v)[8], int rr) {
+    float amax = 0.f;
+#pragma unroll
+    for (int i = 0; i < 8; ++i) {
+      if (!isv) { v[i].x *= gg[i].x; v[i].y *= gg[i].y; v[i].z *= gg[i].z; v[i].w *= gg[i].w; }
+      amax = fmaxf(amax, fmaxf(fmaxf(fabsf(v[i].x), fabsf(v[i].y)), fmaxf(fabsf(v[i].z), fabsf(v[i].w))));
+    }
+#pragma unroll
+    for (int o = 32; o >= 1; o >>= 1) amax = fmaxf(amax, __shfl_xor(amax, o));
+    const float inv = amax > 0.f ? 6.0f / amax : 0.f;
+    if (lane == 0) scl[rr] = amax * (1.f / 6.0f);
+    u32x4 o4;
+#pragma unroll
+    for (int c = 0; c < 4; ++c) {
+      const float4 t0 = v[2 * c], t1 = v[2 * c + 1];
+      unsigned w = 0;
+      w = __builtin_amdgcn_cvt_scalef32_pk_fp4_f32(w, t0.x * inv, t0.y * inv, 1.0f, 0);
+      w = __builtin_amdgcn_cvt_scalef32_pk_fp4_f32(w, t0.z * inv, t0.w * inv, 1.0f, 1);
+      w = __builtin_amdgcn_cvt_scalef32_pk_fp4_f32(w, t1.x * inv, t1.y * inv, 1.0f, 2);
+      w = __builtin_amdgcn_cvt_scalef32_pk_fp4_f32(w, t1.z * inv, t1.w * inv, 1.0f, 3);
+      o4[c] = w;
+    }
+    *(u32x4*)(out8 + (size_t)rr * 1024 + lane * 16) = o4;
+  };
+  for (int rr = worker; rr < 16384; rr += 2 * nworkers) {
+    const int rb = rr + nworkers;
+    const bool hasb = rb < 16384;
+    const float* s0 = tbl + (size_t)rr * 2048;
+    const float* s1 = tbl + (size_t)(hasb ? rb : rr) * 2048;
+    float4 va[8], vb[8];
+#pragma unroll
+    for (int j = 0; j < 2; ++j)
+#pragma unroll
+      for (int q = 0; q < 4; ++q) va[j * 4 + q] = *(const float4*)(s0 + j * 1024 + lane * 16 + q * 4);
+#pragma unroll
+    for (int j = 0; j < 2; ++j)
+#pragma unroll
+      for (int q = 0; q < 4; ++q) vb[j * 4 + q] = *(const float4*)(s1 + j * 1024 + lane * 16 + q * 4);
+    finish(va, rr);
+    if (hasb) finish(vb, rb);
+  }
+}
+
 DI void phase_prep(const Params& p, char* smem) {
   const int lane = threadIdx.x & 63, wid = threadIdx.x >> 6;
-  for (int r = blockIdx.x * 8 + wid; r < T_TOK + 1024; r += gridDim.x * 8) {
-    if (r < T_TOK) rms_row_to_bf16(p.x + (size_t)r * 2048, p.g_mix, p.hbuf + (size_t)r * 2048, lane);
-    else rms_row_to_bf16(p.mem + (size_t)(r - T_TOK) * 2048, p.g_mem, p.memn + (size_t)(r - T_TOK) * 2048, lane);
+  for (int r2 = blockIdx.x * 8 + wid; r2 < (T_TOK + 1024) / 2; r2 += gridDim.x * 8) {
+    const int r = 2 * r2;
+    if (r < T_TOK) rms_rows2_to_bf16(p.x + (size_t)r * 2048, p.x + (size_t)(r + 1) * 2048, p.g_mix, p.hbuf + (size_t)r * 2048, p.hbuf + (size_t)(r + 1) * 2048, lane);
+    else rms_rows2_to_bf16(p.mem + (size_t)(r - T_TOK) * 2048, p.mem + (size_t)(r + 1 - T_TOK) * 2048, p.g_mem, p.memn + (size_t)(r - T_TOK) * 2048, p.memn + (size_t)(r + 1 - T_TOK) * 2048, lane);
   }
   float* tile = (float*)smem;
-  for (int id0 = blockIdx.x; id0 < 5184; id0 += gridDim.x) {
+  for (int id0 = blockIdx.x; id0 < 1296; id0 += gridDim.x) {
     int id = id0;
     const float* W; bfr* Wt; int K, N; const float* cs = nullptr; const float* rsc = nullptr;
-    if (id < 2048) { W = p.w_in; Wt = p.wInT; K = 2048; N = 4096; }
-    else if ((id -= 2048) < 1024) { W = p.w_out; Wt = p.wOutT; K = 2048; N = 2048; }
-    else if ((id -= 1024) < 1024) { W = p.w_pq; Wt = p.wPqT; K = 2048; N = 2048; rsc = p.g_ffn; }
-    else if ((id -= 1024) < 256) { W = p.w_cq; Wt = p.wCqT; K = 2048; N = 512; rsc = p.g_cross; }
-    else if ((id -= 256) < 256) { W = p.w_ck; Wt = p.wCkT; K = 2048; N = 512; }
-    else if ((id -= 256) < 256) { W = p.w_cv; Wt = p.wCvT; K = 2048; N = 512; }
-    else if ((id -= 256) < 256) { W = p.w_co; Wt = p.wCoT; K = 512; N = 2048; }
-    else { id -= 256; const int g = id >> 4; id &= 15; W = p.w_pool + g * 65536; Wt = p.wPoolT + g * 65536; K = 256; N = 256; cs = p.pool_scale + g * 256; }
-    const int ntn = N >> 6;
+    if (id < 512) { W = p.w_in; Wt = p.wInT; K = 2048; N = 4096; }
+    else if ((id -= 512) < 256) { W = p.w_out; Wt = p.wOutT; K = 2048; N = 2048; }
+    else if ((id -= 256) < 256) { W = p.w_pq; Wt = p.wPqT; K = 2048; N = 2048; rsc = p.g_ffn; }
+    else if ((id -= 256) < 64) { W = p.w_cq; Wt = p.wCqT; K = 2048; N = 512; rsc = p.g_cross; }
+    else if ((id -= 64) < 64) { W = p.w_ck; Wt = p.wCkT; K = 2048; N = 512; }
+    else if ((id -= 64) < 64) { W = p.w_cv; Wt = p.wCvT; K = 2048; N = 512; }
+    else if ((id -= 64) < 64) { W = p.w_co; Wt = p.wCoT; K = 512; N = 2048; }
+    else { id -= 64; const int g = id >> 2; id &= 3; W = p.w_pool + g * 65536; Wt = p.wPoolT + g * 65536; K = 256; N = 256; cs = p.pool_scale + g * 256; }
+    const int ntn = N >> 8;
     const int kt = id / ntn, nt = id % ntn;
-    transpose_tile(W, K, N, kt * 64, nt * 64, Wt, tile, cs, rsc);
+    transpose_strip(W, K, N, kt * 64, nt * 256, Wt, tile, cs, rsc);
   }
   for (int i = blockIdx.x * NTHREADS + threadIdx.x; i < T_TOK; i += gridDim.x * NTHREADS) { p.rowss1[i] = 0.f; p.rowss2[i] = 0.f; }
   convert_f32_bf16(p.sk1f, p.sk1, 128 * 128 / 8);
   convert_f32_bf16(p.sk2f, p.sk2, 128 * 128 / 8);
-  for (int r = blockIdx.x * 8 + wid; r < 2 * 16384; r += gridDim.x * 8) {
-    const bool isv = r >= 16384;
-    const int rr = isv ? r - 16384 : r;
-    const float* src = (isv ? p.w_v : p.w_u) + (size_t)rr * 2048;
-    float4 v[8];
-    float amax = 0.f;
-#pragma unroll
-    for (int j = 0; j < 2; ++j)
-#pragma unroll
-      for (int q = 0; q < 4; ++q) {
-        v[j * 4 + q] = *(const float4*)(src + j * 1024 + lane * 16 + q * 4);
-        if (!isv) {
-          const float4 gg = *(const float4*)(p.g_ffn + j * 1024 + lane * 16 + q * 4);
-          v[j * 4 + q].x *= gg.x; v[j * 4 + q].y *= gg.y; v[j * 4 + q].z *= gg.z; v[j * 4 + q].w *= gg.w;
-        }
-        const float4 t = v[j * 4 + q];
-        amax = fmaxf(amax, fmaxf(fmaxf(fabsf(t.x), fabsf(t.y)), fmaxf(fabsf(t.z), fabsf(t.w))));
-      }
-#pragma unroll
-    for (int o = 32; o >= 1; o >>= 1) amax = fmaxf(amax, __shfl_xor(amax, o));
-    {
-      const float inv = amax > 0.f ? 6.0f / amax : 0.f;
-      if (lane == 0) (isv ? p.sv : p.su)[rr] = amax * (1.f / 6.0f);
-      u32x4 o4;
-#pragma unroll
-      for (int c = 0; c < 4; ++c) {
-        const float4 t0 = v[2 * c], t1 = v[2 * c + 1];
-        unsigned w = 0;
-        w = __builtin_amdgcn_cvt_scalef32_pk_fp4_f32(w, t0.x * inv, t0.y * inv, 1.0f, 0);
-        w = __builtin_amdgcn_cvt_scalef32_pk_fp4_f32(w, t0.z * inv, t0.w * inv, 1.0f, 1);
-        w = __builtin_amdgcn_cvt_scalef32_pk_fp4_f32(w, t1.x * inv, t1.y * inv, 1.0f, 2);
-        w = __builtin_amdgcn_cvt_scalef32_pk_fp4_f32(w, t1.z * inv, t1.w * inv, 1.0f, 3);
-        o4[c] = w;
-      }
-      *(u32x4*)((isv ? p.wV8 : p.wU8) + (size_t)rr * 1024 + lane * 16) = o4;
-    }
-  }
+  quant_rows_fp4<true>(p, blockIdx.x * 8 + wid, gridDim.x * 8, lane);
 }
 
 DI void phase_inproj(const Params& p, char* smem) {
@@ -555,27 +634,81 @@
 
 DI void phase_mix_attn(const Params& p, char* smem) {
   const int tid = threadIdx.x, lane = tid & 63, w = tid >> 6, fr = lane & 15, fq = lane >> 4;
-  for (int id = blockIdx.x; id < 3072 + 256; id += gridDim.x) {
-    if (id < 3072) {
-      const int br = id >> 10, rem = id & 1023;
-      const int dl = (br == 0) ? 1 : (br == 1 ? 4 : 16);
+  {
+    char* sK = smem;
+    char* sV = smem + 65536;
+    u32x4 kr[8], vr[8];
+    bf16x8 qn[4];
+    auto decode = [&](int id, int& br, int& dl, int& bh, int& r, int& l0) {
+      br = id >> 10;
+      const int rem = id & 1023;
+      dl = (br == 0) ? 1 : (br == 1 ? 4 : 16);
       const int nblk = 32 / dl;
-      const int bh = rem >> 5, rn = rem & 31;
-      const int r = rn / nblk, nb = rn % nblk;
-      const int l0 = nb * 128;
+      bh = rem >> 5;
+      const int rn = rem & 31;
+      r = rn / nblk;
+      l0 = (rn % nblk) * 128;
+    };
+    auto issue = [&](int id) {
+      int br, dl, bh, r, l0;
+      decode(id, br, dl, bh, r, l0);
       const size_t base = (size_t)bh * 4096 * 128 + (size_t)r * 128;
+      const bfr* Kb = p.kbuf + base;
+      const bfr* Vb = p.vbuf + base;
+      const int kvstride = dl * 128, key0 = l0 - 128;
+#pragma unroll
+      for (int i = 0; i < 8; ++i) {
+        const int e = tid + i * 512, key = e >> 4, c = e & 15, lk = key0 + key;
+        const int lkc = lk < 0 ? 0 : lk;
+        const unsigned msk = lk < 0 ? 0u : 0xffffffffu;
+        kr[i] = *(const u32x4*)(Kb + (long)lkc * kvstride + c * 8);
+        vr[i] = *(const u32x4*)(Vb + (long)lkc * kvstride + c * 8);
+        kr[i] &= u32x4{msk, msk, msk, msk};
+        vr[i] &= u32x4{msk, msk, msk, msk};
+      }
+      const bfr* qrow = p.qbuf + base + (long)(l0 + w * 16 + fr) * kvstride;
+#pragma unroll
+      for (int kk = 0; kk < 4; ++kk) qn[kk] = *(const bf16x8*)(qrow + kk * 32 + fq * 8);
+    };
+    const bool remap = (gridDim.x == 256);
+    const int nround = remap ? 12 : (3072 + (int)gridDim.x - 1) / (int)gridDim.x;
+    auto item_of = [&](int k) -> int {
+      if (!remap) return k * (int)gridDim.x + (int)blockIdx.x;
+      const int xcd = blockIdx.x & 7, slot = blockIdx.x >> 3;
+      const int bh = (k / 3) * 8 + xcd, br = k % 3;
+      return (br * 32 + bh) * 32 + slot;
+    };
+    if (item_of(0) < 3072) issue(item_of(0));
+    for (int k = 0; k < nround; ++k) {
+      const int id = item_of(k);
+      if (id >= 3072) break;
+      __syncthreads();
+#pragma unroll
+      for (int i = 0; i < 8; ++i) {
+        const int e = tid + i * 512, key = e >> 4, c = e & 15;
+        *(u32x4*)(sK + key * 256 + ((c ^ (key & 15)) << 4)) = kr[i];
+        *(u32x4*)(sV + key * 288 + c * 16) = vr[i];
+      }
+      bf16x8 qf[4];
+#pragma unroll
+      for (int kk = 0; kk < 4; ++kk) qf[kk] = qn[kk];
+      __syncthreads();
+      const int nid = (k + 1 < nround) ? item_of(k + 1) : 3072;
+      if (nid < 3072) issue(nid);
+      int br, dl, bh, r, l0;
+      decode(id, br, dl, bh, r, l0);
       float mx, l;
       const int b = bh >> 3, h = bh & 7;
       const int tt = b * 4096 + (l0 + w * 16 + fr) * dl + r;
-      bfr* dst = p.ob + (size_t)br * T_TOK * 1024 + (size_t)tt * 1024 + h * 128 + fq * 4;
-      attn_core<true>(p.qbuf + base, dl * 128, l0, p.kbuf + base, p.vbuf + base, dl * 128, l0 - 128, smem,
-                      [&](int dt, f32x4 a, float lsum) {
-                        const float il = 1.f / lsum;
-                        u32x2 v; v[0] = pack2(a[0] * il, a[1] * il); v[1] = pack2(a[2] * il, a[3] * il);
-                        *(u32x2*)(dst + dt * 16) = v;
-                      }, mx, l);
+      bfr* obase = p.ob + (size_t)br * T_TOK * 1024 + h * 128;
+      const int tq0 = b * 4096 + r, lw = l0 + w * 16;
+      attn_compute<true>(qf, l0, l0 - 128, smem,
+                         [&](int q) { return obase + (size_t)(tq0 + (lw + q) * dl) * 1024; }, mx, l);
       if (fq == 0) p.lse[(size_t)br * T_TOK * 8 + (size_t)tt * 8 + h] = mx + __builtin_amdgcn_logf(l);
-    } else {
+    }
+  }
+  for (int id = 3072 + blockIdx.x; id < 3072 + 256; id += gridDim.x) {
+    {
       const int ci = id - 3072;
       const int sub = tid >> 7, cgp = tid & 127;
       const int wdw = 2 << (cgp >> 5);
@@ -647,7 +780,8 @@
   }
 }
 
-DI void phase_gemm_resid(const bfr* A, int lda, const bfr* Bt, int K, const float* resid, float* xout, bfr* xb, float* rowss, char* smem) {
+template <bool RESID_BF16>
+DI void phase_gemm_resid(const bfr* A, int lda, const bfr* Bt, int K, const void* resid, bfr* xb, float* rowss, char* smem) {
   auto epi = [&](const Acc8& acc0, int pm, int pn, int wr, int wc, int fr, int fq) {
 #pragma unroll
     for (int ai = 0; ai < 2; ++ai)
@@ -661,9 +795,14 @@
           for (int n = 0; n < 2; ++n) {
             const int col = 256 * pn + 128 * bj + 32 * wc + 16 * n + 4 * fq;
             const f32x4 v = acc0[ai][bj][m][n];
-            const float4 r = *(const float4*)(resid + (size_t)row * 2048 + col);
+            float4 r;
+            if (RESID_BF16) {
+              const u32x2 t = *(const u32x2*)((const bfr*)resid + (size_t)row * 2048 + col);
+              r.x = bflo(t[0]); r.y = bfhi(t[0]); r.z = bflo(t[1]); r.w = bfhi(t[1]);
+            } else {
+              r = *(const float4*)((const float*)resid + (size_t)row * 2048 + col);
+            }
             float4 o; o.x = r.x + v[0]; o.y = r.y + v[1]; o.z = r.z + v[2]; o.w = r.w + v[3];
-            *(float4*)(xout + (size_t)row * 2048 + col) = o;
             u32x2 ob; ob[0] = pack2(o.x, o.y); ob[1] = pack2(o.z, o.w);
             *(u32x2*)(xb + (size_t)row * 2048 + col) = ob;
             ss += o.x * o.x + o.y * o.y + o.z * o.z + o.w * o.w;
@@ -674,12 +813,6 @@
       }
   };
   gemm8((LAS unsigned char*)smem, A, lda, Bt, T_TOK, 2048, K, gridDim.x, blockIdx.x, epi);
-}
-
-DI void phase_rms(const float* xin, const float* g, bfr* out) {
-  const int lane = threadIdx.x & 63, wid = threadIdx.x >> 6;
-  for (int r = blockIdx.x * 8 + wid; r < T_TOK; r += gridDim.x * 8)
-    rms_row_to_bf16(xin + (size_t)r * 2048, g, out + (size_t)r * 2048, lane);
 }
 
 DI void phase_gemm_pq(const Params& p, char* smem) {
@@ -716,6 +849,9 @@
       }
     };
     gemm8((LAS unsigned char*)smem, p.memn, 2048, p.wCkT, 1024, 1024, 2048, 16, blockIdx.x - half, epi);
+  } else {
+    const int nidle = gridDim.x - (half + 16);
+    quant_rows_fp4<false>(p, (blockIdx.x - (half + 16)) * 8 + (threadIdx.x >> 6), nidle * 8, threadIdx.x & 63);
   }
 }
 
@@ -725,13 +861,9 @@
     const int b = id >> 7, h = (id >> 5) & 3, qt = id & 31;
     float mx, l;
     const size_t kvb = (size_t)(b * 4 + h) * 256 * 128;
-    bfr* dst = p.oc + (size_t)(b * 4096 + qt * 128 + w * 16 + fr) * 512 + h * 128 + fq * 4;
+    bfr* obase = p.oc + (size_t)(b * 4096 + qt * 128 + w * 16) * 512 + h * 128;
     attn_core<false>(p.qc + (size_t)b * 4096 * 512 + h * 128, 512, qt * 128, p.kc + kvb, p.vc + kvb, 128, 0, smem,
-                     [&](int dt, f32x4 a, float lsum) {
-                       const float il = 1.f / lsum;
-                       u32x2 v; v[0] = pack2(a[0] * il, a[1] * il); v[1] = pack2(a[2] * il, a[3] * il);
-                       *(u32x2*)(dst + dt * 16) = v;
-                     }, mx, l);
+                     [&](int q) { return obase + (size_t)q * 512; }, mx, l);
   }
 }
 
@@ -1041,22 +1173,15 @@
         SB();
       }
     }
+    float ss = 0.f;
+#pragma unroll
+    for (int i = 0; i < 16; ++i) { ys[i] += hs[i]; ss += ys[i][0] * ys[i][0] + ys[i][1] * ys[i][1]; }
     float ye[32];
 #pragma unroll
     for (int i = 0; i < 16; ++i) {
       ye[2 * i] = flag4 ? ys[i][1] : ys[i][0];
       ye[2 * i + 1] = flag4 ? ys[i][0] : ys[i][1];
     }
-    float ss = 0.f;
-#pragma unroll
-    for (int j = 0; j < 2; ++j)
-#pragma unroll
-      for (int q = 0; q < 4; ++q) {
-        const float4 a = *(const float4*)(p.xres + (size_t)tok * 2048 + j * 1024 + lane * 16 + q * 4);
-        const int b0 = j * 16 + q * 4;
-        ye[b0] += a.x; ye[b0 + 1] += a.y; ye[b0 + 2] += a.z; ye[b0 + 3] += a.w;
-        ss += ye[b0] * ye[b0] + ye[b0 + 1] * ye[b0 + 1] + ye[b0 + 2] * ye[b0 + 2] + ye[b0 + 3] * ye[b0 + 3];
-      }
     ss = wave_sum(ss);
     const float rs = rsqrtf(ss * (1.f / 2048.f) + 1e-6f);
 #pragma unroll
@@ -1092,19 +1217,84 @@
   epoch += 1u;
 }
 
+#define XB_TMO      128
+#define XB_XCNT(j)  (256  + 64 * (j))
+#define XB_XSUB(j)  (1280 + 64 * (j))
+#define XB_XGEN(j)  (2304 + 64 * (j))
+#define XB_TOP      3328
+#define XB_TOPGEN   3392
+#define XCD_BAR_WORDS 3456
+#define XB_SPIN_CAP (1u << 20)
+DI unsigned xb_ld(unsigned* p)              { return __hip_atomic_load(p, __ATOMIC_RELAXED, __HIP_MEMORY_SCOPE_AGENT); }
+DI unsigned xb_add(unsigned* p, unsigned v) { return __hip_atomic_fetch_add(p, v, __ATOMIC_RELAXED, __HIP_MEMORY_SCOPE_AGENT); }
+DI unsigned xb_xcc_id() { return (unsigned)__builtin_amdgcn_s_getreg((3 << 11) | 20) & 0xFu; }
+#define XB_SPIN(cond, bar) do { unsigned _sp = 0; while (cond) { __builtin_amdgcn_s_sleep(1); \
+    if ((++_sp & 255u) == 0u) { if (xb_ld(&(bar)[XB_TMO])) break; if (_sp > XB_SPIN_CAP) { atomicAdd(&(bar)[XB_TMO], 1u); break; } } } } while (0)
+struct XcdBarrier { unsigned* bar; unsigned x; volatile LAS unsigned* st; };
+DI XcdBarrier xcd_barrier_post(unsigned* bar, volatile LAS unsigned* st) {
+  XcdBarrier b; b.bar = bar; b.x = xb_xcc_id(); b.st = st;
+  if (threadIdx.x == 0) (void)xb_add(&bar[XB_XCNT(b.x)], 1u);
+  return b;
+}
+DI void xcd_barrier_complete(unsigned* bar, unsigned x, unsigned& nloc, unsigned& nx) {
+  const unsigned G = gridDim.x * gridDim.y * gridDim.z;
+  unsigned sum, cnt, mine, sp = 0u;
+  for (;;) {
+    sum = 0u; cnt = 0u; mine = 0u;
+#pragma unroll
+    for (unsigned j = 0; j < 16; ++j) { const unsigned c = xb_ld(&bar[XB_XCNT(j)]); sum += c; cnt += (c > 0u) ? 1u : 0u; mine = (j == x) ? c : mine; }
+    if (sum == G) break;
+    __builtin_amdgcn_s_sleep(1);
+    if ((++sp & 255u) == 0u) { if (xb_ld(&bar[XB_TMO])) break; if (sp > XB_SPIN_CAP) { atomicAdd(&bar[XB_TMO], 1u); break; } }
+  }
+  nloc = mine > 0u ? mine : 1u; nx = cnt > 0u ? cnt : 1u;
+}
+DI void xcd_barrier(const XcdBarrier& b) {
+  asm volatile("s_waitcnt vmcnt(0)" ::: "memory");
+  __syncthreads();
+  if (threadIdx.x == 0) {
+    unsigned* bar = b.bar;
+    __builtin_amdgcn_s_waitcnt(0);
+    unsigned nloc = b.st[0], nx = b.st[1];
+    if (nloc == 0u) { xcd_barrier_complete(bar, b.x, nloc, nx); b.st[0] = nloc; b.st[1] = nx; }
+    const unsigned old = xb_add(&bar[XB_XSUB(b.x)], 1u);
+    const unsigned gen = old / nloc;
+    if (old + 1u == (gen + 1u) * nloc) {
+      __builtin_amdgcn_fence(__ATOMIC_RELEASE, "agent");
+      asm volatile("s_waitcnt vmcnt(0)" ::: "memory");
+      const unsigned og = xb_add(&bar[XB_TOP], 1u);
+      const unsigned tg = og / nx;
+      if (og + 1u == (tg + 1u) * nx) xb_add(&bar[XB_TOPGEN], 1u);
+      else XB_SPIN(xb_ld(&bar[XB_TOPGEN]) == tg, bar);
+      __builtin_amdgcn_fence(__ATOMIC_ACQUIRE, "agent");
+      xb_add(&bar[XB_XGEN(b.x)], 1u);
+      asm volatile("s_waitcnt vmcnt(0)" ::: "memory");
+    } else {
+      XB_SPIN(xb_ld(&bar[XB_XGEN(b.x)]) == gen, bar);
+      __builtin_amdgcn_fence(__ATOMIC_ACQUIRE, "agent");
+      asm volatile("s_waitcnt vmcnt(0)" ::: "memory");
+    }
+  }
+  __syncthreads();
+}
+
 __global__ void __launch_bounds__(NTHREADS) mega(Params p, int phase_lo, int phase_hi) {
   __shared__ __attribute__((aligned(16))) char smem[SMEM_BYTES];
   cg::grid_group grid = cg::this_grid();
   unsigned epoch = 0;
-#define PHASE(k, call) if (phase_lo <= (k) && (k) < phase_hi) { if ((k) > phase_lo) { if ((k) == 1) grid.sync(); else grid_barrier(p.bar, epoch); } call; if ((DUP_MASK >> (k)) & 1) { grid_barrier(p.bar, epoch); call; } }
+  volatile LAS unsigned* xst = (volatile LAS unsigned*)(smem + SMEM_BYTES - 16);
+  if (threadIdx.x == 0) { xst[0] = 0u; xst[1] = 0u; }
+  __syncthreads();
+  const XcdBarrier xbar = xcd_barrier_post(p.bar + 64, xst);
+#define PHASE(k, call) if (phase_lo <= (k) && (k) < phase_hi) { if ((k) > phase_lo) { if ((k) == 1) grid.sync(); else xcd_barrier(xbar); } call; if ((DUP_MASK >> (k)) & 1) { xcd_barrier(xbar); call; } }
   PHASE(0, phase_prep(p, smem))
   PHASE(1, phase_inproj(p, smem))
   PHASE(2, phase_mix_attn(p, smem))
   PHASE(3, phase_pool_combine(p, smem))
-  PHASE(4, phase_gemm_resid(p.hbuf, 2048, p.wOutT, 2048, p.x, p.xres, p.x2b, p.rowss1, smem))
+  PHASE(4, phase_gemm_resid<false>(p.hbuf, 2048, p.wOutT, 2048, p.x, p.x2b, p.rowss1, smem))
   PHASE(6, phase_cross_proj(p, smem))
   PHASE(7, phase_cross_attn(p, smem))
-  if (ABL != 2) PHASE(8, phase_gemm_resid(p.oc, 512, p.wCoT, 512, p.xres, p.xres, p.hbuf, p.rowss2, smem))
+  if (ABL != 2) PHASE(8, phase_gemm_resid<true>(p.oc, 512, p.wCoT, 512, p.x2b, p.hbuf, p.rowss2, smem))
   PHASE(10, phase_gemm_pq(p, smem))
   PHASE(11, phase_peer_route(p, smem))
   PHASE(12, phase_peer_expert(p))
@@ -1132,7 +1322,7 @@
   p.su = (float*)take(65536); p.sv = (float*)take(65536);
   p.memn = (bfr*)take(4 * MB); p.kc = (bfr*)take(1 * MB); p.vc = (bfr*)take(1 * MB);
   p.hbuf = (bfr*)take(64 * MB);
-  p.bar = (unsigned*)take(256);
+  p.bar = (unsigned*)take(256 + XCD_BAR_WORDS * 4);
   p.rowss1 = (float*)take(65536); p.rowss2 = (float*)take(65536);
   const size_t r2 = off;
   p.qbuf = (bfr*)take(32 * MB); p.kbuf = (bfr*)take(32 * MB); p.vbuf = (bfr*)take(32 * MB);
@@ -1156,7 +1346,7 @@
     if (per_cu > 1) per_cu = 1;
     grid_blocks = cus * per_cu;
   }
-  hipMemsetAsync(p.bar, 0, 256, stream);
+  hipMemsetAsync(p.bar, 0, 256 + XCD_BAR_WORDS * 4, stream);
 #if MULTI_LAUNCH
   for (int ph = 0; ph < NPHASE; ++ph) hipLaunchKernelGGL(mega, dim3(grid_blocks), dim3(NTHREADS), 0, stream, p, ph, ph + 1);
 #else
```

Result: faster. 1.717 ms (-12.4%).
